# Kernel tuning notes

Hardware: AMD Instinct MI355X
Metric: run time of the kernel (lower is better)

## Reference

```python
import jax
import jax.numpy as jnp
from jax import lax

D_MODEL = 1024
BATCH = 8
SEQ = 2048
DEPTH = 2

N_META = 16
RMS_EPS = 1e-6
LN_EPS = 1e-5
D_A = D_MODEL // 2
D_B = D_MODEL // 2
CONV_A_WIDTH = 31
CONV_B_WIDTH = 3
EVEN_COLS = 2 * D_A + 3 * D_B
HEAD_DIM = 64
N_Q_HEADS = 8
N_KV_HEADS = 2
GQA_GROUP = N_Q_HEADS // N_KV_HEADS
D_ATT = N_Q_HEADS * HEAD_DIM
D_KV = N_KV_HEADS * HEAD_DIM
WINDOW = 128
BLOCK = 128
ROPE_THETA = 10000.0
RWKV_HEAD = 64
D_R = D_MODEL // 2
N_R_HEADS = D_R // RWKV_HEAD
LORA_W = 64
LORA_A = 64
LORA_G = 128
RWKV_GN_EPS = 64e-5
ATT_COLS = D_ATT + 2 * D_KV
RWKV_COLS = 3 * D_R + LORA_W + LORA_A + LORA_G
ODD_COLS = ATT_COLS + RWKV_COLS
D_FF = 2816
FF_CONV_WIDTH = 3
NEG_INF = -1e30


def rms_norm(x, g):
    xf = x.astype(jnp.float32)
    y = xf * lax.rsqrt(jnp.mean(xf * xf, axis=-1, keepdims=True) + RMS_EPS)
    return (y * g.astype(jnp.float32)).astype(x.dtype)


def layer_norm(x, g, b):
    xf = x.astype(jnp.float32)
    mu = jnp.mean(xf, axis=-1, keepdims=True)
    var = jnp.mean(jnp.square(xf - mu), axis=-1, keepdims=True)
    y = (xf - mu) * lax.rsqrt(var + LN_EPS)
    return (y * g.astype(jnp.float32) + b.astype(jnp.float32)).astype(x.dtype)


def causal_dwconv(x, w):
    k_width, ch = w.shape
    return lax.conv_general_dilated(
        x, w[:, None, :].astype(x.dtype), window_strides=(1,),
        padding=[(k_width - 1, 0)], dimension_numbers=('NWC', 'WIO', 'NWC'),
        feature_group_count=ch)


def rope(x, pos):
    half = x.shape[-1] // 2
    inv = ROPE_THETA ** (-jnp.arange(half, dtype=jnp.float32) / half)
    ang = pos.astype(jnp.float32)[:, None] * inv[None, :]
    cos = jnp.cos(ang)[None, :, None, :]
    sin = jnp.sin(ang)[None, :, None, :]
    xf = x.astype(jnp.float32)
    x1, x2 = xf[..., :half], xf[..., half:]
    return jnp.concatenate([x1 * cos - x2 * sin, x2 * cos + x1 * sin], axis=-1).astype(x.dtype)


def conformer_conv_group(a_val, a_gate, conv_w, ln_g, ln_b):
    u = a_val * jax.nn.sigmoid(a_gate)
    u = causal_dwconv(u, conv_w)
    return jax.nn.silu(layer_norm(u, ln_g, ln_b))


def short_conv_group(gate_b, gate_c, x_in, conv_w):
    return gate_b * causal_dwconv(gate_c * x_in, conv_w)


def even_mixer(h, w_in, conv_a, ln_a_g, ln_a_b, conv_b, w_out):
    p = h @ w_in
    a_val, a_gate, g_b, g_c, x_in = jnp.split(
        p, [D_A, 2 * D_A, 2 * D_A + D_B, 2 * D_A + 2 * D_B], axis=-1)
    y = jnp.concatenate([conformer_conv_group(a_val, a_gate, conv_a, ln_a_g, ln_a_b),
                         short_conv_group(g_b, g_c, x_in, conv_b)], axis=-1)
    return y @ w_out


def swa_sink_attention(q, k, v, sinks):
    bsz, t_len = q.shape[:2]
    pad = BLOCK - N_META
    t_pad = t_len + pad
    nb = t_pad // BLOCK
    padt = lambda z: jnp.pad(z, ((0, 0), (pad, 0), (0, 0), (0, 0)))
    qb = padt(q).reshape(bsz, nb, BLOCK, N_KV_HEADS, GQA_GROUP, HEAD_DIM)
    kb = padt(k).reshape(bsz, nb, BLOCK, N_KV_HEADS, HEAD_DIM)
    vb = padt(v).reshape(bsz, nb, BLOCK, N_KV_HEADS, HEAD_DIM)

    def band(z):
        prev = jnp.pad(z, ((0, 0), (1, 0), (0, 0), (0, 0), (0, 0)))[:, :-1]
        return jnp.concatenate([prev, z], axis=2)

    k_band, v_band = band(kb), band(vb)
    k_meta, v_meta = k[:, :N_META], v[:, :N_META]
    scale = HEAD_DIM ** -0.5
    s_band = jnp.einsum('bnqkgd,bnskd->bnkgqs', qb, k_band).astype(jnp.float32) * scale
    s_meta = jnp.einsum('bnqkgd,bmkd->bnkgqm', qb, k_meta).astype(jnp.float32) * scale

    blk0 = jnp.arange(nb)[:, None] * BLOCK
    t_pos = blk0 + jnp.arange(BLOCK)[None, :]
    s_pos = blk0 - BLOCK + jnp.arange(2 * BLOCK)[None, :]
    dist = t_pos[:, :, None] - s_pos[:, None, :]
    band_ok = (s_pos[:, None, :] >= BLOCK) & (dist >= 0) & (dist < WINDOW)
    meta_ok = (pad + jnp.arange(N_META))[None, None, :] <= t_pos[:, :, None]
    s_band = jnp.where(band_ok[None, :, None, None], s_band, NEG_INF)
    s_meta = jnp.where(meta_ok[None, :, None, None], s_meta, NEG_INF)
    s_sink = jnp.broadcast_to(
        sinks.astype(jnp.float32).reshape(1, 1, N_KV_HEADS, GQA_GROUP, 1, 1),
        s_band.shape[:-1] + (1,))
    prob = jax.nn.softmax(jnp.concatenate([s_band, s_meta, s_sink], axis=-1), axis=-1)
    p_band = prob[..., :2 * BLOCK].astype(v.dtype)
    p_meta = prob[..., 2 * BLOCK:2 * BLOCK + N_META].astype(v.dtype)
    out = (jnp.einsum('bnkgqs,bnskd->bnqkgd', p_band, v_band)
           + jnp.einsum('bnkgqm,bmkd->bnqkgd', p_meta, v_meta))
    return out.reshape(bsz, t_pad, D_ATT)[:, pad:]


def wkv7_scan(r, w, k, v, a, b):
    bsz, _, nh, n = r.shape

    def step(s, inp):
        r_t, w_t, k_t, v_t, a_t, b_t = inp
        sa = jnp.einsum('bhij,bhj->bhi', s, a_t)
        s = s * w_t[:, :, None, :] + sa[..., None] * b_t[:, :, None, :] + v_t[..., None] * k_t[:, :, None, :]
        return s, jnp.einsum('bhij,bhj->bhi', s, r_t)

    xs = tuple(jnp.moveaxis(z, 1, 0) for z in (r, w, k, v, a, b))
    s0 = jnp.zeros((bsz, nh, n, n), jnp.float32)
    _, y = lax.scan(step, s0, xs)
    return jnp.moveaxis(y, 0, 1)


def rwkv7_group(pr, mu, w0, w2, a0, a2, g2, k_k, k_a, r_k, lnx_g, lnx_b):
    f32 = jnp.float32
    bsz, t_len, _ = pr.shape
    pr = pr.astype(f32)
    prev = jnp.pad(pr, ((0, 0), (1, 0), (0, 0)))[:, :-1]
    pr = pr + (prev - pr) * mu.astype(f32)
    r, k, v, wd, ad, gd = jnp.split(
        pr, [D_R, 2 * D_R, 3 * D_R, 3 * D_R + LORA_W, 3 * D_R + LORA_W + LORA_A], axis=-1)
    w_log = -jax.nn.softplus(-(w0.astype(f32) + jnp.tanh(wd) @ w2.astype(f32))) - 0.5
    decay = jnp.exp(-jnp.exp(w_log))
    alpha = jax.nn.sigmoid(a0.astype(f32) + ad @ a2.astype(f32))
    g = jax.nn.sigmoid(gd) @ g2.astype(f32)
    heads = lambda z: z.reshape(bsz, t_len, N_R_HEADS, RWKV_HEAD)
    kk = heads(k * k_k.astype(f32))
    kk = kk / jnp.maximum(jnp.sqrt(jnp.sum(kk * kk, axis=-1, keepdims=True)), 1e-12)
    k = k * (1.0 + (alpha - 1.0) * k_a.astype(f32))
    r_h, k_h, v_h, a_h = heads(r), heads(k), heads(v), heads(alpha)
    y = wkv7_scan(r_h, heads(decay), k_h, v_h, -kk, kk * a_h)
    mean = jnp.mean(y, axis=-1, keepdims=True)
    var = jnp.mean(jnp.square(y - mean), axis=-1, keepdims=True)
    y = ((y - mean) * lax.rsqrt(var + RWKV_GN_EPS)).reshape(bsz, t_len, D_R)
    y = y * lnx_g.astype(f32) + lnx_b.astype(f32)
    bonus = jnp.sum(r_h * k_h * r_k.astype(f32), axis=-1, keepdims=True) * v_h
    y = y + bonus.reshape(bsz, t_len, D_R)
    return y * g


def odd_mixer(h, w_in, sinks, mu, w0, w2, a0, a2, g2, k_k, k_a, r_k, lnx_g, lnx_b, w_out):
    bsz, t_len, _ = h.shape
    p = h @ w_in
    q = p[..., :D_ATT].reshape(bsz, t_len, N_Q_HEADS, HEAD_DIM)
    k = p[..., D_ATT:D_ATT + D_KV].reshape(bsz, t_len, N_KV_HEADS, HEAD_DIM)
    v = p[..., D_ATT + D_KV:ATT_COLS].reshape(bsz, t_len, N_KV_HEADS, HEAD_DIM)
    pos = jnp.arange(t_len)
    y_att = swa_sink_attention(rope(q, pos), rope(k, pos), v, sinks)
    y_rwkv = rwkv7_group(p[..., ATT_COLS:], mu, w0, w2, a0, a2, g2, k_k, k_a, r_k, lnx_g, lnx_b)
    y = jnp.concatenate([y_att.astype(h.dtype), y_rwkv.astype(h.dtype)], axis=-1)
    return y @ w_out


def conv_glu(h, w_up, conv_w, conv_b, w_down):
    u = h @ w_up
    gate, val = u[..., :D_FF], u[..., D_FF:]
    gate = causal_dwconv(gate, conv_w) + conv_b.astype(h.dtype)
    return (jax.nn.silu(gate) * val) @ w_down


def setup_inputs(seed: int = 0) -> dict:
    key = jax.random.key(seed)
    ks = iter(jax.random.split(key, 32))
    f32 = jnp.float32
    nrm = lambda shape, s: jax.random.normal(next(ks), shape, f32) * s
    uni = lambda shape, lo, hi: jax.random.uniform(next(ks), shape, f32, lo, hi)
    ne = (DEPTH + 1) // 2
    no = DEPTH // 2
    return {
        'x': nrm((BATCH, SEQ, D_MODEL), 1.0),
        'meta_tokens': nrm((N_META, D_MODEL), 1.0),
        'norm_mix': 1.0 + nrm((DEPTH, D_MODEL), 0.02),
        'norm_ffn': 1.0 + nrm((DEPTH, D_MODEL), 0.02),
        'norm_final': 1.0 + nrm((D_MODEL,), 0.02),
        'ev_w_in': nrm((ne, D_MODEL, EVEN_COLS), D_MODEL ** -0.5),
        'ev_conv_a': nrm((ne, CONV_A_WIDTH, D_A), CONV_A_WIDTH ** -0.5),
        'ev_ln_a_g': 1.0 + nrm((ne, D_A), 0.02),
        'ev_ln_a_b': nrm((ne, D_A), 0.02),
        'ev_conv_b': nrm((ne, CONV_B_WIDTH, D_B), CONV_B_WIDTH ** -0.5),
        'ev_w_out': nrm((ne, D_A + D_B, D_MODEL), (D_A + D_B) ** -0.5),
        'od_w_in': nrm((no, D_MODEL, ODD_COLS), D_MODEL ** -0.5),
        'od_sinks': nrm((no, N_Q_HEADS), 0.5),
        'od_mu': uni((no, RWKV_COLS), 0.0, 1.0),
        'od_w0': uni((no, D_R), -6.0, -1.0),
        'od_w2': nrm((no, LORA_W, D_R), 0.1),
        'od_a0': nrm((no, D_R), 0.1),
        'od_a2': nrm((no, LORA_A, D_R), 0.1),
        'od_g2': nrm((no, LORA_G, D_R), LORA_G ** -0.5),
        'od_k_k': 0.85 + nrm((no, D_R), 0.02),
        'od_k_a': 1.0 + nrm((no, D_R), 0.02),
        'od_r_k': nrm((no, N_R_HEADS, RWKV_HEAD), 0.1),
        'od_lnx_g': 1.0 + nrm((no, D_R), 0.02),
        'od_lnx_b': nrm((no, D_R), 0.02),
        'od_w_out': nrm((no, D_ATT + D_R, D_MODEL), (D_ATT + D_R) ** -0.5),
        'ff_w_up': nrm((DEPTH, D_MODEL, 2 * D_FF), D_MODEL ** -0.5),
        'ff_conv': nrm((DEPTH, FF_CONV_WIDTH, D_FF), FF_CONV_WIDTH ** -0.5),
        'ff_conv_b': nrm((DEPTH, D_FF), 0.02),
        'ff_w_down': nrm((DEPTH, D_FF, D_MODEL), D_FF ** -0.5),
    }


def reference(x, meta_tokens, norm_mix, norm_ffn, norm_final,
              ev_w_in, ev_conv_a, ev_ln_a_g, ev_ln_a_b, ev_conv_b, ev_w_out,
              od_w_in, od_sinks, od_mu, od_w0, od_w2, od_a0, od_a2, od_g2,
              od_k_k, od_k_a, od_r_k, od_lnx_g, od_lnx_b, od_w_out,
              ff_w_up, ff_conv, ff_conv_b, ff_w_down):
    bsz = x.shape[0]
    meta = jnp.broadcast_to(meta_tokens[None].astype(x.dtype), (bsz, N_META, D_MODEL))
    h = jnp.concatenate([meta, x], axis=1)
    for i in range(DEPTH):
        hn = rms_norm(h, norm_mix[i])
        j = i // 2
        if i % 2 == 0:
            h = h + even_mixer(hn, ev_w_in[j], ev_conv_a[j], ev_ln_a_g[j], ev_ln_a_b[j],
                               ev_conv_b[j], ev_w_out[j])
        else:
            h = h + odd_mixer(hn, od_w_in[j], od_sinks[j], od_mu[j], od_w0[j], od_w2[j],
                              od_a0[j], od_a2[j], od_g2[j], od_k_k[j], od_k_a[j], od_r_k[j],
                              od_lnx_g[j], od_lnx_b[j], od_w_out[j])
        h = h + conv_glu(rms_norm(h, norm_ffn[i]), ff_w_up[i], ff_conv[i], ff_conv_b[i], ff_w_down[i])
    return rms_norm(h, norm_final)[:, N_META:]
```

## Files before the change

kernel.hip:

```cpp
#include <hip/hip_runtime.h>
#include <hip/hip_cooperative_groups.h>
#include <cstdio>
#include <cstdint>
namespace cg = cooperative_groups;

#ifndef MK_N_LAUNCHES
#define MK_N_LAUNCHES 1
#endif

constexpr int NB = 8, SEQ = 2048, NMETA = 16, TT = SEQ + NMETA, DM = 1024;
constexpr int MR = NB * SEQ;
constexpr int MP = MR + 256;
constexpr int DFF = 2816, FCH = 1408;
constexpr int NIN = 2560;
constexpr int PRW = 1792;

constexpr size_t EO_PART = (size_t)1 << 20, EO_HM = (size_t)89 << 20, EO_EDGE_G = EO_HM + (size_t)MP * DFF * 2, EO_EDGE_V = EO_EDGE_G + (size_t)65 * 2 * DFF * 4, EO_HALO = EO_EDGE_V + (size_t)65 * 2 * DFF * 4;
namespace pg8 {
#define PG8_LAS __attribute__((address_space(3)))
typedef unsigned short bf16_t;
typedef short bf16x8 __attribute__((ext_vector_type(8)));
typedef float f32x4 __attribute__((ext_vector_type(4)));
typedef unsigned u32x4 __attribute__((ext_vector_type(4)));
constexpr int BM = 256, BK = 64, HALF = 128, HTB = HALF * BK * 2  , STAGE_BYTES = 8 * HTB, NXCD = 8, WGM = 8;

__host__ __device__ __forceinline__ int lds_byte(int r, int c) { const int st = (r >> 4) * 2 + (c >> 5), rr = r & 15, cc = c & 31, ob = rr * 64 + cc * 2; return st * 1024 + (ob ^ (((ob >> 9) & 1) << 5)); }
__host__ __device__ __forceinline__ void stage_rc(int b, int& R, int& C) { const int st = b / 1024, sb = b % 1024, swz = sb ^ (((sb >> 9) & 1) << 5); R = (st >> 1) * 16 + swz / 64; C = (st & 1) * 32 + (swz % 64) / 2; }
__host__ __device__ __forceinline__ int perm32(int rho) { const int n = rho >> 4, i = rho & 15; return 8 * (i >> 2) + 4 * n + (i & 3); }

struct Unit { int pm, pn; };
struct Gemm { const bf16_t* A; const bf16_t* Bt; int M, N, K, lda, ldb; };

struct StaticOrder {
    int nM, nN, nwg, G, c;
    __host__ __device__ void init(int M, int N, int G_, int c_) { nM = M / BM; nN = N / BM; nwg = nM * nN; G = G_; c = c_; }
    __host__ __device__ bool next(int i, Unit& u) const {
        const long L = (long)i * G + c; if (L >= nwg) return false;
        int wgid = (int)L; { const int q = nwg / NXCD, r = nwg % NXCD, xcd = wgid % NXCD, off = wgid / NXCD; wgid = (xcd < r ? xcd * (q + 1) : r * (q + 1) + (xcd - r) * q) + off; }
        const int nig = WGM * nN, gid = wgid / nig, fm = gid * WGM, gsz = (nM - fm) < WGM ? (nM - fm) : WGM;
        u.pm = fm + ((wgid % nig) % gsz); u.pn = (wgid % nig) / gsz; return true;
    }
    __device__ __forceinline__ void a_ready(const Unit&) const {}
    __device__ __forceinline__ void done(const Unit&) const {}
};

__device__ __forceinline__ unsigned cvt_pk_bf16(float lo, float hi) { unsigned r; asm volatile("v_cvt_pk_bf16_f32 %0, %1, %2" : "=v"(r) : "v"(lo), "v"(hi)); return r; }
__device__ __forceinline__ u32x4 pack8(const f32x4 a, const f32x4 b) { u32x4 w; w.x = cvt_pk_bf16(a[0], a[1]); w.y = cvt_pk_bf16(a[2], a[3]); w.z = cvt_pk_bf16(b[0], b[1]); w.w = cvt_pk_bf16(b[2], b[3]); return w; }
__device__ __forceinline__ float sigmoidf_(float x) { return __builtin_amdgcn_rcpf(1.0f + __expf(-x)); }
__device__ __forceinline__ f32x4 sig4(const f32x4 x) { return (f32x4){sigmoidf_(x[0]), sigmoidf_(x[1]), sigmoidf_(x[2]), sigmoidf_(x[3])}; }
__device__ __forceinline__ float row_rstd(const float* part, int row) {
    const f32x4* p = (const f32x4*)(part + (size_t)row * 16); const f32x4 a = p[0], b = p[1], c = p[2], d = p[3];
    const float s = ((a[0] + a[1]) + (a[2] + a[3])) + ((b[0] + b[1]) + (b[2] + b[3])) + ((c[0] + c[1]) + (c[2] + c[3])) + ((d[0] + d[1]) + (d[2] + d[3]));
    return rsqrtf(s * (1.0f / 1024.0f) + 1e-6f);
}
__device__ __forceinline__ int tpos_of_row(int row) { return row < MR ? (NMETA + (row & (SEQ - 1))) : (row < MR + NMETA ? row - MR : 0); }

struct EpiIn0 {
    static constexpr bool PERM = true, AFTER_DRAIN = false;
    bf16_t* U; bf16_t* WC; bf16_t* GB; const float* part;
    __device__ __forceinline__ void operator()(const f32x4 (&acc)[2][2][4][2], const Unit& u, int wr, int wc, int fr, int fq) const {
        const int row0 = u.pm * BM + wr * 64 + fr;
#pragma unroll
        for (int ai = 0; ai < 2; ++ai)
#pragma unroll
            for (int m = 0; m < 4; ++m) {
                const int row = row0 + ai * HALF + m * 16; const float rs = row_rstd(part, row);
                if (u.pn < 8) {
                    bf16_t* dst = (u.pn < 4 ? U : WC) + (size_t)row * 512 + (u.pn & 3) * 128 + wc * 32 + 8 * fq;
                    const f32x4 a0 = acc[ai][0][m][0] * rs, a1 = acc[ai][0][m][1] * rs, b0 = acc[ai][1][m][0] * rs, b1 = acc[ai][1][m][1] * rs;
                    f32x4 o0, o1;
                    if (u.pn < 4) { o0 = a0 * sig4(b0); o1 = a1 * sig4(b1); } else { o0 = a0 * b0; o1 = a1 * b1; }
                    *(u32x4*)dst = pack8(o0, o1);
                } else {
#pragma unroll
                    for (int bj = 0; bj < 2; ++bj) { bf16_t* dst = GB + (size_t)row * 512 + (u.pn - 8) * 256 + bj * HALF + wc * 32 + 8 * fq;
                        *(u32x4*)dst = pack8(acc[ai][bj][m][0] * rs, acc[ai][bj][m][1] * rs); }
                }
            }
    }
};
struct EpiRes {
    static constexpr bool PERM = true, AFTER_DRAIN = false;
    const float* base; float* out; float* hmeta; bf16_t* Abuf; float* part; int mode; int in_nat, out_nat;
    __device__ __forceinline__ void operator()(const f32x4 (&acc)[2][2][4][2], const Unit& u, int wr, int wc, int fr, int fq) const {
        const size_t tb = (size_t)(u.pm * 4 + u.pn) * 65536; const int wl = ((wr * 4 + wc) * 64 + fq * 16 + fr) * 8;
#pragma unroll
        for (int ai = 0; ai < 2; ++ai)
#pragma unroll
            for (int m = 0; m < 4; ++m) {
                const int lr = wr * 64 + fr + ai * HALF + m * 16, row = u.pm * BM + lr; float ss = 0.f;
#pragma unroll
                for (int bj = 0; bj < 2; ++bj) { const int col = u.pn * BM + bj * HALF + wc * 32 + 8 * fq;
                    const size_t nat = (size_t)row * DM + col, blk = tb + (size_t)(((ai * 4 + m) * 2 + bj) * 4096) + wl;
                    const float* ip = base + (in_nat ? nat : blk); float* op = out + (out_nat ? nat : blk);
                    f32x4 h0 = *(const f32x4*)ip, h1 = *(const f32x4*)(ip + 4);
                    h0 += acc[ai][bj][m][0]; h1 += acc[ai][bj][m][1];
                    *(f32x4*)op = h0; *(f32x4*)(op + 4) = h1;
                    if (mode) { ss += (h0[0] * h0[0] + h0[1] * h0[1]) + (h0[2] * h0[2] + h0[3] * h0[3]) + (h1[0] * h1[0] + h1[1] * h1[1]) + (h1[2] * h1[2] + h1[3] * h1[3]);
                        *(u32x4*)(Abuf + (size_t)row * DM + col) = pack8(h0, h1); } }
                if (mode) { ss += __shfl_xor(ss, 16); ss += __shfl_xor(ss, 32); if (fq == 0) part[(size_t)row * 16 + u.pn * 4 + wc] = ss; }
            }
    }
};
__device__ __forceinline__ float dpp_ror1(float x) { return __builtin_bit_cast(float, __builtin_amdgcn_update_dpp(0, __builtin_bit_cast(int, x), 0x121, 0xF, 0xF, false)); }
__device__ __forceinline__ float dpp_ror2(float x) { return __builtin_bit_cast(float, __builtin_amdgcn_update_dpp(0, __builtin_bit_cast(int, x), 0x122, 0xF, 0xF, false)); }
__device__ __forceinline__ f32x4 ror1_4(const f32x4 v) { return (f32x4){dpp_ror1(v[0]), dpp_ror1(v[1]), dpp_ror1(v[2]), dpp_ror1(v[3])}; }
__device__ __forceinline__ f32x4 ror2_4(const f32x4 v) { return (f32x4){dpp_ror2(v[0]), dpp_ror2(v[1]), dpp_ror2(v[2]), dpp_ror2(v[3])}; }
__device__ __forceinline__ f32x4 silu4(const f32x4 z) { return z * sig4(z); }
struct EpiUpConv {
    static constexpr bool PERM = true, AFTER_DRAIN = false;
    unsigned char* ws; const float* cw; const float* cb;
    __device__ __forceinline__ void operator()(const f32x4 (&acc)[2][2][4][2], const Unit& u, int wr, int wc, int fr, int fq) const {
        bf16_t* HM = (bf16_t*)(ws + EO_HM); float* EDGE_G = (float*)(ws + EO_EDGE_G); float* EDGE_V = (float*)(ws + EO_EDGE_V); float* HALO = (float*)(ws + EO_HALO); const float* part = (const float*)(ws + EO_PART);
        const int c0 = u.pn * 128 + wc * 32 + 8 * fq, row0 = u.pm * BM + wr * 64 + fr;
        PG8_LAS f32x4* X = (PG8_LAS f32x4*)131072;
        if (fr >= 14) {
#pragma unroll
            for (int ai = 0; ai < 2; ++ai) { const float rs = row_rstd(part, row0 + ai * HALF + 48); const int sidx = ((((2 * ai + wr) * 2 + (fr - 14)) * 4 + wc) * 4 + fq) * 2; X[sidx] = acc[ai][0][3][0] * rs; X[sidx + 1] = acc[ai][0][3][1] * rs;
                if (ai == 1 && u.pm < 64 && wr == 1) { float* hp = HALO + ((size_t)(u.pm * 2 + (fr - 14))) * 2816 + c0; *(f32x4*)hp = acc[1][0][3][0] * rs; *(f32x4*)(hp + 4) = acc[1][0][3][1] * rs; } }
            if (u.pm == 64 && wr == 0) { const float rs = row_rstd(part, row0); float* hp = HALO + ((size_t)(64 * 2 + (fr - 14))) * 2816 + c0; *(f32x4*)hp = acc[0][0][0][0] * rs; *(f32x4*)(hp + 4) = acc[0][0][0][1] * rs; }
        }
        asm volatile("s_waitcnt lgkmcnt(0)\n\ts_barrier" ::: "memory");
        const f32x4 w0a = *(const f32x4*)(cw + c0), w0b = *(const f32x4*)(cw + c0 + 4), w1a = *(const f32x4*)(cw + 2816 + c0), w1b = *(const f32x4*)(cw + 2816 + c0 + 4),
                    w2a = *(const f32x4*)(cw + 5632 + c0), w2b = *(const f32x4*)(cw + 5632 + c0 + 4), bba = *(const f32x4*)(cb + c0), bbb = *(const f32x4*)(cb + c0 + 4);
#pragma unroll
        for (int ai = 0; ai < 2; ++ai) {
            const int sg = 2 * ai + wr;
            f32x4 x15a = (f32x4){0.f, 0.f, 0.f, 0.f}, x15b = x15a, x14a = x15a, x14b = x15a;
            if (sg > 0 && fr < 2) { const int b15 = ((((sg - 1) * 2 + 1) * 4 + wc) * 4 + fq) * 2, b14 = ((((sg - 1) * 2 + 0) * 4 + wc) * 4 + fq) * 2; x15a = X[b15]; x15b = X[b15 + 1]; x14a = X[b14]; x14b = X[b14 + 1]; }
            f32x4 q1a = x15a, q1b = x15b, q2a = x14a, q2b = x14b;
#pragma unroll
            for (int m = 0; m < 4; ++m) {
                const int row = row0 + ai * HALF + m * 16; const float rs = row_rstd(part, row);
                const f32x4 ga = acc[ai][0][m][0] * rs, gb = acc[ai][0][m][1] * rs;
                const f32x4 r1a = ror1_4(ga), r1b = ror1_4(gb), r2a = ror2_4(ga), r2b = ror2_4(gb);
                f32x4 p1a = r1a, p1b = r1b, p2a = r2a, p2b = r2b;
                if (m > 0) { if (fr < 1) { p1a = q1a; p1b = q1b; } if (fr < 2) { p2a = q2a; p2b = q2b; } }
                else { if (fr == 0) { p1a = x15a; p1b = x15b; p2a = x14a; p2b = x14b; } else if (fr == 1) { p2a = x15a; p2b = x15b; } }
                q1a = r1a; q1b = r1b; q2a = r2a; q2b = r2b;
                const f32x4 va = acc[ai][1][m][0] * rs, vb = acc[ai][1][m][1] * rs;
                if (sg == 0 && m == 0 && fr < 2) {
                    float* eg = EDGE_G + ((size_t)(u.pm * 2 + fr)) * 2816 + c0; float* ev = EDGE_V + ((size_t)(u.pm * 2 + fr)) * 2816 + c0;
                    *(f32x4*)eg = ga; *(f32x4*)(eg + 4) = gb; *(f32x4*)ev = va; *(f32x4*)(ev + 4) = vb;
                } else {
                    const f32x4 za = w0a * p2a + w1a * p1a + w2a * ga + bba, zb = w0b * p2b + w1b * p1b + w2b * gb + bbb;
                    *(u32x4*)(HM + (size_t)row * 2816 + c0) = pack8(silu4(za) * va, silu4(zb) * vb);
                }
                asm volatile("" ::: "memory");
            }
        }
    }
};
struct EpiIn1 {
    static constexpr bool PERM = true, AFTER_DRAIN = false;
    bf16_t* Q; bf16_t* KB; bf16_t* VB; bf16_t* PR; const float* part; const float* ropec; const float* ropes;
    __device__ __forceinline__ void operator()(const f32x4 (&acc)[2][2][4][2], const Unit& u, int wr, int wc, int fr, int fq) const {
        const int row0 = u.pm * BM + wr * 64 + fr;
#pragma unroll
        for (int ai = 0; ai < 2; ++ai)
#pragma unroll
            for (int m = 0; m < 4; ++m) {
                const int row = row0 + ai * HALF + m * 16; const float rs = row_rstd(part, row);
                if (u.pn >= 3) {
#pragma unroll
                    for (int bj = 0; bj < 2; ++bj) *(u32x4*)(PR + (size_t)row * PRW + (u.pn - 3) * 256 + bj * HALF + wc * 32 + 8 * fq) = pack8(acc[ai][bj][m][0] * rs, acc[ai][bj][m][1] * rs);
                } else {
                    const f32x4 a0 = acc[ai][0][m][0] * rs, a1 = acc[ai][0][m][1] * rs, b0 = acc[ai][1][m][0] * rs, b1 = acc[ai][1][m][1] * rs;
                    if (u.pn == 2 && wc >= 2) {
                        bf16_t* dst = VB + (size_t)row * 128 + (wc - 2) * 64 + 8 * fq;
                        *(u32x4*)dst = pack8(a0, a1); *(u32x4*)(dst + 32) = pack8(b0, b1);
                    } else {
                        const int t = tpos_of_row(row);
                        const f32x4 c0 = *(const f32x4*)(ropec + t * 32 + 8 * fq), c1 = *(const f32x4*)(ropec + t * 32 + 8 * fq + 4);
                        const f32x4 s0 = *(const f32x4*)(ropes + t * 32 + 8 * fq), s1 = *(const f32x4*)(ropes + t * 32 + 8 * fq + 4);
                        const f32x4 x0 = a0 * c0 - b0 * s0, x1 = a1 * c1 - b1 * s1, y0 = b0 * c0 + a0 * s0, y1 = b1 * c1 + a1 * s1;
                        bf16_t* dst = (u.pn == 2) ? KB + (size_t)row * 128 + wc * 64 + 8 * fq : Q + (size_t)row * 512 + (u.pn * 4 + wc) * 64 + 8 * fq;
                        *(u32x4*)dst = pack8(x0, x1); *(u32x4*)(dst + 32) = pack8(y0, y1);
                    }
                }
            }
    }
};

template <class Epi, class Sched, bool ALIGN_EPI = false, bool SP2 = false, int CK = 0, int CLDA = 0, int CLDB = 0>
__device__ __forceinline__ void gemm_phase(PG8_LAS unsigned char* lds, const Gemm g, const Sched& S, const Epi& E, const int tid_in) {
    int tid_ = tid_in; asm volatile("" : "+v"(tid_));
    const int tid = tid_, wid = __builtin_amdgcn_readfirstlane(tid >> 6), lane = tid & 63, wr = wid >> 2, wc = wid & 3, fr = lane & 15, fq = lane >> 4;
    const int K = CK ? CK : g.K, nt = K / BK; const int lda_ = CLDA ? CLDA : g.lda, ldb_ = CLDB ? CLDB : g.ldb;
    unsigned voffA[2], voffB[2];
#pragma unroll
    for (int i = 0; i < 2; ++i) { int R, C; stage_rc(tid * 16 + i * 8192, R, C); const int Rb = Epi::PERM ? ((R & ~31) + perm32(R & 31)) : R;
        voffA[i] = (unsigned)(R * lda_ + C) * 2u; voffB[i] = (unsigned)(Rb * ldb_ + C) * 2u; }
    const size_t kstep = (size_t)(BK * 2);
    const size_t hstepA = (size_t)HALF * lda_ * 2, hstepB = (size_t)HALF * ldb_ * 2;
    const size_t tstepA = 2 * hstepA, tstepB = 2 * hstepB;
    const unsigned ldsw = (unsigned)wid * 1024u;
    const int aoff = lds_byte(wr * 64 + fr, fq * 8), boff = lds_byte(wc * 32 + fr, fq * 8);
#define PG8_SA(b, h) (((b) * 2 + (h)) * HTB)
#define PG8_SB(b, h) ((4 + (b) * 2 + (h)) * HTB)
#define PG8_STAGE(bufoff, gbase, voff) do { _Pragma("unroll") for (int _i = 0; _i < 2; ++_i) \
        __builtin_amdgcn_global_load_lds((const unsigned*)((const char*)(gbase) + (voff)[_i]), (PG8_LAS unsigned*)(lds + (bufoff) + ldsw + _i * 8192), 16, 0, 0); } while (0)
#define PG8_LDA(dst, b, h) do { _Pragma("unroll") for (int m = 0; m < 4; ++m) _Pragma("unroll") for (int k = 0; k < 2; ++k) dst[m][k] = *(const PG8_LAS bf16x8*)(lds + PG8_SA(b, h) + aoff + m * 2048 + k * 1024); } while (0)
#define PG8_LDB(dst, b, h) do { _Pragma("unroll") for (int n = 0; n < 2; ++n) _Pragma("unroll") for (int k = 0; k < 2; ++k) dst[n][k] = *(const PG8_LAS bf16x8*)(lds + PG8_SB(b, h) + boff + n * 2048 + k * 1024); } while (0)
#define PG8_MMA(ai, bj, At, Bt) do { __builtin_amdgcn_s_setprio(1); _Pragma("unroll") for (int m = 0; m < 4; ++m) _Pragma("unroll") for (int n = 0; n < 2; ++n) _Pragma("unroll") for (int k = 0; k < 2; ++k) \
        acc[ai][bj][m][n] = __builtin_amdgcn_mfma_f32_16x16x32_bf16(Bt[n][k], At[m][k], acc[ai][bj][m][n], 0, 0, 0); __builtin_amdgcn_s_setprio(0); } while (0)
#define PG8_WAIT_V(n) asm volatile("s_waitcnt vmcnt(" #n ")" ::: "memory")
#define PG8_WAIT_L(n) asm volatile("s_waitcnt lgkmcnt(" #n ")" ::: "memory")
#define PG8_BAR __builtin_amdgcn_s_barrier()
#define PG8_SCHED __builtin_amdgcn_sched_barrier(0)
    Unit cur, nxt; int ui = 0;
    if (!S.next(0, cur)) return;
    f32x4 acc[2][2][4][2];
#pragma unroll
    for (int a = 0; a < 2; ++a)
#pragma unroll
        for (int b = 0; b < 2; ++b)
#pragma unroll
            for (int m = 0; m < 4; ++m)
#pragma unroll
                for (int n = 0; n < 2; ++n) acc[a][b][m][n] = (f32x4){0.f, 0.f, 0.f, 0.f};
    bf16x8 At[4][2], B0[2][2], B1[2][2];
    const char* cA = (const char*)g.A + (size_t)cur.pm * tstepA; const char* cB = (const char*)g.Bt + (size_t)cur.pn * tstepB;
    S.a_ready(cur);
    if constexpr (SP2) {
        PG8_STAGE(PG8_SB(0, 0), cB, voffB); PG8_STAGE(PG8_SB(0, 1), cB + hstepB, voffB); PG8_STAGE(PG8_SA(0, 0), cA, voffA); PG8_STAGE(PG8_SA(0, 1), cA + hstepA, voffA);
        if (wr == 1) PG8_BAR;
        PG8_WAIT_V(2); PG8_BAR;
        PG8_STAGE(PG8_SB(1, 0), cB + kstep, voffB); PG8_STAGE(PG8_SA(1, 0), cA + kstep, voffA); PG8_STAGE(PG8_SB(1, 1), cB + hstepB + kstep, voffB);
        PG8_WAIT_V(6); PG8_BAR;
    } else {
        PG8_STAGE(PG8_SB(0, 0), cB, voffB); PG8_STAGE(PG8_SA(0, 0), cA, voffA); PG8_STAGE(PG8_SB(0, 1), cB + hstepB, voffB); PG8_STAGE(PG8_SA(0, 1), cA + hstepA, voffA);
        if (wr == 1) PG8_BAR;
        PG8_WAIT_V(4); PG8_BAR;
        PG8_STAGE(PG8_SB(1, 0), cB + kstep, voffB); PG8_STAGE(PG8_SA(1, 0), cA + kstep, voffA); PG8_STAGE(PG8_SB(1, 1), cB + hstepB + kstep, voffB);
        PG8_WAIT_V(6); PG8_BAR;
    }
    for (;;) {
        const bool has_next = S.next(ui + 1, nxt);
        const char* nA = has_next ? (const char*)g.A + (size_t)nxt.pm * tstepA : cA; const char* nB = has_next ? (const char*)g.Bt + (size_t)nxt.pn * tstepB : cB;
        for (int t = 0; t < nt; t += 2) {
            const bool last = (t == nt - 2);
            const char* a1 = cA + (size_t)(t + 1) * kstep;
            const char* a2 = last ? nA : cA + (size_t)(t + 2) * kstep; const char* b2 = last ? nB : cB + (size_t)(t + 2) * kstep;
            const char* a3 = a2 + kstep; const char* b3 = b2 + kstep;
            if (last && has_next) S.a_ready(nxt);
            if constexpr (SP2) {
            PG8_LDB(B0, 0, 0); PG8_LDB(B1, 0, 1); PG8_SCHED; PG8_LDA(At, 0, 0); PG8_STAGE(PG8_SA(1, 1), a1 + hstepA, voffA);
            PG8_WAIT_V(8); PG8_WAIT_L(0); PG8_BAR; PG8_MMA(0, 0, At, B0); PG8_MMA(0, 1, At, B1); PG8_BAR; PG8_SCHED;
            PG8_LDA(At, 0, 1); PG8_STAGE(PG8_SB(0, 0), b2, voffB); PG8_STAGE(PG8_SB(0, 1), b2 + hstepB, voffB); PG8_STAGE(PG8_SA(0, 0), a2, voffA);
            PG8_WAIT_V(8); PG8_WAIT_L(0); PG8_BAR; PG8_MMA(1, 0, At, B0); PG8_MMA(1, 1, At, B1); PG8_BAR; PG8_SCHED;
            PG8_LDB(B0, 1, 0); PG8_LDB(B1, 1, 1); PG8_SCHED; PG8_LDA(At, 1, 0); PG8_STAGE(PG8_SA(0, 1), a2 + hstepA, voffA);
            PG8_WAIT_V(8); PG8_WAIT_L(0); PG8_BAR; PG8_MMA(0, 0, At, B0); PG8_MMA(0, 1, At, B1); PG8_BAR; PG8_SCHED;
            PG8_LDA(At, 1, 1); PG8_STAGE(PG8_SB(1, 0), b3, voffB); PG8_STAGE(PG8_SB(1, 1), b3 + hstepB, voffB); PG8_STAGE(PG8_SA(1, 0), a3, voffA);
            PG8_WAIT_V(8); PG8_WAIT_L(0); PG8_BAR; PG8_MMA(1, 0, At, B0); PG8_MMA(1, 1, At, B1); PG8_BAR; PG8_SCHED;
            } else {
            PG8_LDB(B0, 0, 0); PG8_SCHED; PG8_LDA(At, 0, 0); PG8_STAGE(PG8_SA(1, 1), a1 + hstepA, voffA);
            PG8_WAIT_L(8); PG8_BAR; PG8_WAIT_L(0); PG8_MMA(0, 0, At, B0); PG8_BAR; PG8_SCHED;
            PG8_LDB(B1, 0, 1); PG8_STAGE(PG8_SB(0, 0), b2, voffB);
            PG8_BAR; PG8_WAIT_L(0); PG8_MMA(0, 1, At, B1); PG8_BAR;
            PG8_LDA(At, 0, 1); PG8_STAGE(PG8_SA(0, 0), a2, voffA);
            PG8_BAR; PG8_WAIT_L(0); PG8_MMA(1, 0, At, B0); PG8_BAR; PG8_SCHED;
            PG8_STAGE(PG8_SB(0, 1), b2 + hstepB, voffB);
            PG8_WAIT_V(6); PG8_BAR; PG8_MMA(1, 1, At, B1); PG8_BAR;
            PG8_LDB(B0, 1, 0); PG8_SCHED; PG8_LDA(At, 1, 0); PG8_STAGE(PG8_SA(0, 1), a2 + hstepA, voffA);
            PG8_WAIT_L(8); PG8_BAR; PG8_WAIT_L(0); PG8_MMA(0, 0, At, B0); PG8_BAR; PG8_SCHED;
            PG8_LDB(B1, 1, 1); PG8_STAGE(PG8_SB(1, 0), b3, voffB);
            PG8_BAR; PG8_WAIT_L(0); PG8_MMA(0, 1, At, B1); PG8_BAR;
            PG8_LDA(At, 1, 1); PG8_STAGE(PG8_SA(1, 0), a3, voffA);
            PG8_BAR; PG8_WAIT_L(0); PG8_MMA(1, 0, At, B0); PG8_BAR; PG8_SCHED;
            PG8_STAGE(PG8_SB(1, 1), b3 + hstepB, voffB);
            PG8_WAIT_V(6); PG8_BAR; PG8_MMA(1, 1, At, B1); PG8_BAR;
            }
        }
        if constexpr (ALIGN_EPI) { if (wr == 0) PG8_BAR; }
        if constexpr (!Epi::AFTER_DRAIN) { E(acc, cur, wr, wc, fr, fq); S.done(cur); }
        if (!has_next) break;
#pragma unroll
        for (int a = 0; a < 2; ++a)
#pragma unroll
            for (int b = 0; b < 2; ++b)
#pragma unroll
                for (int m = 0; m < 4; ++m)
#pragma unroll
                    for (int n = 0; n < 2; ++n) acc[a][b][m][n] = (f32x4){0.f, 0.f, 0.f, 0.f};
        cur = nxt; cA = nA; cB = nB; ++ui;
        if constexpr (ALIGN_EPI) { if (wr == 1) PG8_BAR; }
    }
    PG8_WAIT_V(0);
    if constexpr (!ALIGN_EPI) { if (wr == 0) PG8_BAR; }
    PG8_BAR;
    if constexpr (Epi::AFTER_DRAIN) { E.fused(acc, cur, wr, wc, fr, fq, lds, wid, lane); S.done(cur); }
#undef PG8_SA
#undef PG8_SB
#undef PG8_STAGE
#undef PG8_LDA
#undef PG8_LDB
#undef PG8_MMA
#undef PG8_WAIT_V
#undef PG8_WAIT_L
#undef PG8_BAR
#undef PG8_SCHED
}
}

constexpr int NWAVES = 8, NTHR = 512;
constexpr int LDS_BYTES = 147456;
#define GAS __attribute__((address_space(1)))
#define LAS __attribute__((address_space(3)))
typedef unsigned short bf16;
typedef unsigned v4u __attribute__((ext_vector_type(4)));
typedef unsigned v2u __attribute__((ext_vector_type(2)));
typedef float f32x4 __attribute__((ext_vector_type(4)));
typedef float f32x2 __attribute__((ext_vector_type(2)));
typedef float f32x16 __attribute__((ext_vector_type(16)));
typedef short bf16x8 __attribute__((ext_vector_type(8)));
typedef short s16x4 __attribute__((ext_vector_type(4)));

constexpr size_t MiB = 1u << 20;
constexpr size_t WS_CTL = 0;
constexpr size_t WS_PART = 1 * MiB;
constexpr size_t WS_ROPE = 3 * MiB;
constexpr size_t WS_HMETA = 4 * MiB;
constexpr size_t WS_LORA = 5 * MiB;
constexpr size_t WS_W = 6 * MiB;
constexpr size_t W_IN0 = WS_W, W_OUT0 = W_IN0 + (size_t)NIN * DM * 2, W_UP0 = W_OUT0 + (size_t)DM * DM * 2, W_DN0 = W_UP0 + (size_t)2 * DFF * DM * 2,
                 W_IN1 = W_DN0 + (size_t)DM * DFF * 2, W_OUT1 = W_IN1 + (size_t)NIN * DM * 2, W_UP1 = W_OUT1 + (size_t)DM * DM * 2, W_DN1 = W_UP1 + (size_t)2 * DFF * DM * 2,
                 W_END = W_DN1 + (size_t)DM * DFF * 2;
constexpr size_t WS_A = 56 * MiB;
constexpr size_t WS_R = 89 * MiB;
static_assert(W_END <= WS_A && WS_A + (size_t)MP * DM * 2 <= WS_R, "ws map");
constexpr size_t R_U = WS_R, R_WC = R_U + (size_t)MP * 512 * 2, R_GB = R_WC + (size_t)MP * 512 * 2, R_Y0 = R_GB + (size_t)MP * 512 * 2;
constexpr size_t R_HM = WS_R, R_EDGE_G = R_HM + (size_t)MP * DFF * 2, R_EDGE_V = R_EDGE_G + (size_t)65 * 2 * DFF * 4, R_HALO = R_EDGE_V + (size_t)65 * 2 * DFF * 4, R_FFN_END = R_HALO + (size_t)65 * 2 * DFF * 4;
constexpr size_t R_Q = WS_R, R_KB = R_Q + (size_t)MP * 512 * 2, R_VB = R_KB + (size_t)MP * 128 * 2, R_PR = R_VB + (size_t)MP * 128 * 2, R_Y1 = R_PR + (size_t)MP * PRW * 2, R_L1_END = R_Y1 + (size_t)MP * DM * 2;
constexpr size_t WS_END = 256 * MiB;
constexpr size_t WS_HFIN = 184 * MiB;
static_assert(EO_PART == WS_PART && EO_HM == R_HM && EO_EDGE_G == R_EDGE_G && EO_EDGE_V == R_EDGE_V && EO_HALO == R_HALO, "epilogue offsets");
static_assert(R_FFN_END <= WS_HFIN && WS_HFIN + (size_t)MR * DM * 4 <= WS_END, "final stream buffer");
static_assert(R_FFN_END <= WS_END && R_L1_END <= WS_END && R_Y0 + (size_t)MP * DM * 2 <= WS_END, "ws map 2");

#define LDS_WAIT() asm volatile("s_waitcnt lgkmcnt(0)" ::: "memory")
__device__ __forceinline__ unsigned f2bf(float f) { unsigned u = __builtin_bit_cast(unsigned, f); return (u + 0x7fffu + ((u >> 16) & 1u)) >> 16; }
__device__ __forceinline__ unsigned pk2(float lo, float hi) { return f2bf(lo) | (f2bf(hi) << 16); }
__device__ __forceinline__ float bf2f(unsigned short v) { return __builtin_bit_cast(float, (unsigned)v << 16); }
__device__ __forceinline__ float bflo(unsigned w) { return __builtin_bit_cast(float, w << 16); }
__device__ __forceinline__ float bfhi(unsigned w) { return __builtin_bit_cast(float, w & 0xffff0000u); }
__device__ __forceinline__ float sigm(float x) { return __builtin_amdgcn_rcpf(1.0f + __expf(-x)); }
__device__ __forceinline__ float dppf(float x, int ctrl_sel) {
    const int v = __builtin_bit_cast(int, x); int r;
    if (ctrl_sel == 0) r = __builtin_amdgcn_update_dpp(v, v, 0xB1, 0xF, 0xF, false);
    else if (ctrl_sel == 1) r = __builtin_amdgcn_update_dpp(v, v, 0x4E, 0xF, 0xF, false);
    else if (ctrl_sel == 2) r = __builtin_amdgcn_update_dpp(v, v, 0x141, 0xF, 0xF, false);
    else r = __builtin_amdgcn_update_dpp(v, v, 0x140, 0xF, 0xF, false);
    return __builtin_bit_cast(float, r);
}
__device__ __forceinline__ float sum16(float x) { x += dppf(x, 0); x += dppf(x, 1); x += dppf(x, 2); x += dppf(x, 3); return x; }

__device__ __forceinline__ void sum16x2(float& x0, float& x1) {
    asm volatile("s_nop 1\n\t"
        "v_add_f32_dpp %0, %0, %0 quad_perm:[1,0,3,2] row_mask:0xf bank_mask:0xf\n\t"
        "v_add_f32_dpp %1, %1, %1 quad_perm:[1,0,3,2] row_mask:0xf bank_mask:0xf\n\t"
        "s_nop 0\n\t"
        "v_add_f32_dpp %0, %0, %0 quad_perm:[2,3,0,1] row_mask:0xf bank_mask:0xf\n\t"
        "v_add_f32_dpp %1, %1, %1 quad_perm:[2,3,0,1] row_mask:0xf bank_mask:0xf\n\t"
        "s_nop 0\n\t"
        "v_add_f32_dpp %0, %0, %0 row_half_mirror row_mask:0xf bank_mask:0xf\n\t"
        "v_add_f32_dpp %1, %1, %1 row_half_mirror row_mask:0xf bank_mask:0xf\n\t"
        "s_nop 0\n\t"
        "v_add_f32_dpp %0, %0, %0 row_mirror row_mask:0xf bank_mask:0xf\n\t"
        "v_add_f32_dpp %1, %1, %1 row_mirror row_mask:0xf bank_mask:0xf\n\t"
        "s_nop 1"
        : "+v"(x0), "+v"(x1));
}
__device__ __forceinline__ float sum32(float x) { x = sum16(x); x += __shfl_xor(x, 16); return x; }
__device__ __forceinline__ float wave_sum(float v) {
#pragma unroll
    for (int o = 1; o < 64; o <<= 1) v += __shfl_xor(v, o);
    return v;
}
__device__ __forceinline__ int row_of(int b, int t) { return t >= NMETA ? b * SEQ + (t - NMETA) : MR + t; }


#define XB_TMO      128
#define XB_XCNT(j)  (256  + 64 * (j))
#define XB_XSUB(j)  (1280 + 64 * (j))
#define XB_XGEN(j)  (2304 + 64 * (j))
#define XB_TOP      3328
#define XB_TOPGEN   3392
#define XCD_BAR_WORDS 3456
#define XB_SPIN_CAP (1u << 18)
constexpr int LDSCTL_OFF = 147328, MISC_OFF = LDSCTL_OFF;
__device__ __forceinline__ unsigned xb_ld(unsigned* p)              { return __hip_atomic_load(p, __ATOMIC_RELAXED, __HIP_MEMORY_SCOPE_AGENT); }
__device__ __forceinline__ unsigned xb_add(unsigned* p, unsigned v) { return __hip_atomic_fetch_add(p, v, __ATOMIC_RELAXED, __HIP_MEMORY_SCOPE_AGENT); }
__device__ __forceinline__ unsigned xb_xcc_id() { return (unsigned)__builtin_amdgcn_s_getreg((3 << 11) | 20) & 0xFu; }
#define XB_SPIN(cond, bar) do { unsigned _sp = 0; while (cond) { __builtin_amdgcn_s_sleep(1); \
    if ((++_sp & 255u) == 0u) { if (xb_ld(&(bar)[XB_TMO])) break; if (_sp > XB_SPIN_CAP) { atomicAdd(&(bar)[XB_TMO], 1u); break; } } } } while (0)
__device__ __forceinline__ void xcd_barrier_complete(unsigned* bar, unsigned x, unsigned& nloc, unsigned& nx) {
    const unsigned G = gridDim.x * gridDim.y * gridDim.z;
    unsigned sum, cnt, mine, sp = 0u;
    for (;;) {
        sum = 0u; cnt = 0u; mine = 0u;
#pragma unroll
        for (unsigned j = 0; j < 16; ++j) { const unsigned c = xb_ld(&bar[XB_XCNT(j)]); sum += c; cnt += (c > 0u) ? 1u : 0u; mine = (j == x) ? c : mine; }
        if (sum == G) break;
        __builtin_amdgcn_s_sleep(1);
        if ((++sp & 255u) == 0u) { if (xb_ld(&bar[XB_TMO])) break; if (sp > XB_SPIN_CAP) { atomicAdd(&bar[XB_TMO], 1u); break; } }
    }
    nloc = mine > 0u ? mine : 1u; nx = cnt > 0u ? cnt : 1u;
}
__device__ __forceinline__ void xcd_barrier(unsigned* bar, volatile LAS unsigned* st, bool t0) {
    asm volatile("s_waitcnt vmcnt(0)" ::: "memory");
    __syncthreads();
    if (t0) {
        const unsigned x = xb_xcc_id();
        __builtin_amdgcn_s_waitcnt(0);
        unsigned nloc = st[0], nx = st[1];
        if (nloc == 0u) { xcd_barrier_complete(bar, x, nloc, nx); st[0] = nloc; st[1] = nx; }
        const unsigned old = xb_add(&bar[XB_XSUB(x)], 1u);
        const unsigned gen = old / nloc;
        if (old + 1u == (gen + 1u) * nloc) {
            __builtin_amdgcn_fence(__ATOMIC_RELEASE, "agent");
            asm volatile("s_waitcnt vmcnt(0)" ::: "memory");
            const unsigned og = xb_add(&bar[XB_TOP], 1u);
            const unsigned tg = og / nx;
            if (og + 1u == (tg + 1u) * nx) xb_add(&bar[XB_TOPGEN], 1u);
            else XB_SPIN(xb_ld(&bar[XB_TOPGEN]) == tg, bar);
            __builtin_amdgcn_fence(__ATOMIC_ACQUIRE, "agent");
            xb_add(&bar[XB_XGEN(x)], 1u);
            asm volatile("s_waitcnt vmcnt(0)" ::: "memory");
        } else {
            XB_SPIN(xb_ld(&bar[XB_XGEN(x)]) == gen, bar);
            __builtin_amdgcn_fence(__ATOMIC_ACQUIRE, "agent");
            asm volatile("s_waitcnt vmcnt(0)" ::: "memory");
        }
    }
    __syncthreads();
}

struct Args { const float* in[29]; float* out; unsigned char* ws; int ph_lo, ph_hi; };
typedef const __attribute__((address_space(4))) Args CArgs;

struct Frame {
    LAS unsigned char* lds; int tid, lane, wave, G, wg;
    float* out; unsigned char* ws;
};

__device__ __forceinline__ int colmap(int kind, int d) {
    if (kind == 0) return d;
    const int tile = d >> 8, bj = (d >> 7) & 1, cc = d & 127;
    if (kind == 1) {
        if (tile < 4) return (bj ? 512 : 0) + 128 * tile + cc;
        if (tile < 8) return (bj ? 2048 : 1536) + 128 * (tile - 4) + cc;
        return 1024 + (d - 2048);
    }
    if (kind == 2) return (bj ? DFF : 0) + 128 * tile + cc;
    const int w = cc >> 5, dd = cc & 31;
    if (tile < 2) return 64 * (4 * tile + w) + 32 * bj + dd;
    if (tile == 2) return (w < 2 ? 512 + 64 * w : 640 + 64 * (w - 2)) + 32 * bj + dd;
    return d;
}
__device__ __forceinline__ void p0_transpose_item(const float* W, int K, int N, bf16* WT, const float* gvec, int kind, LAS float* scr, int item, int nblk, int lane) {
    const int kb = item / nblk, db = item % nblk, k0 = 64 * kb, d0 = 32 * db, n0 = colmap(kind, d0);
#pragma unroll 8
    for (int i = 0; i < 32; ++i) { const int kk = 2 * i + (lane >> 5); float v = W[(size_t)(k0 + kk) * N + n0 + (lane & 31)]; if (gvec) v *= gvec[k0 + kk]; scr[kk * 33 + (lane & 31)] = v; }
    LDS_WAIT(); asm volatile("" ::: "memory");
    const int c = lane & 7;
#pragma unroll
    for (int j = 0; j < 4; ++j) { const int n = (lane >> 3) + 8 * j; const LAS float* s = scr + (8 * c) * 33 + n;
        v4u o; o.x = pk2(s[0 * 33], s[1 * 33]); o.y = pk2(s[2 * 33], s[3 * 33]); o.z = pk2(s[4 * 33], s[5 * 33]); o.w = pk2(s[6 * 33], s[7 * 33]);
        *(GAS v4u*)(WT + (size_t)(d0 + n) * K + k0 + 8 * c) = o; }
    LDS_WAIT(); asm volatile("" ::: "memory");
}
__device__ __forceinline__ void p0_job(Frame& F, LAS float* scr, int gw, int NGW, int& base, const float* W, int K, int N, size_t dst, const float* g, int kind) {
    const int nblk = N / 32, nitems = (K / 64) * nblk;
    int it = gw - (base % NGW); if (it < 0) it += NGW;
    for (; it < nitems; it += NGW) p0_transpose_item(W, K, N, (bf16*)(F.ws + dst), g, kind, scr, it, nblk, F.lane);
    base += nitems;
}
__device__ __forceinline__ void p0_prologue(Frame& F, CArgs& A) {
    LAS float* scr = (LAS float*)(F.lds + F.wave * 16384);
    const int gw = F.wg * NWAVES + F.wave, NGW = F.G * NWAVES, lane = F.lane;
    unsigned char* ws = F.ws;
    const float* norm_mix = A.in[2]; const float* norm_ffn = A.in[3];
    int base = 0;
    p0_job(F, scr, gw, NGW, base, A.in[5], DM, NIN, W_IN0, norm_mix, 1);
    p0_job(F, scr, gw, NGW, base, A.in[10], DM, DM, W_OUT0, nullptr, 0);
    p0_job(F, scr, gw, NGW, base, A.in[25], DM, 2 * DFF, W_UP0, norm_ffn, 2);
    p0_job(F, scr, gw, NGW, base, A.in[28], DFF, DM, W_DN0, nullptr, 0);
    p0_job(F, scr, gw, NGW, base, A.in[11], DM, NIN, W_IN1, norm_mix + DM, 3);
    p0_job(F, scr, gw, NGW, base, A.in[24], DM, DM, W_OUT1, nullptr, 0);
    p0_job(F, scr, gw, NGW, base, A.in[25] + (size_t)DM * 2 * DFF, DM, 2 * DFF, W_UP1, norm_ffn + DM, 2);
    p0_job(F, scr, gw, NGW, base, A.in[28] + (size_t)DFF * DM, DFF, DM, W_DN1, nullptr, 0);
    p0_job(F, scr, gw, NGW, base, A.in[15], 64, 512, WS_LORA, nullptr, 0);
    p0_job(F, scr, gw, NGW, base, A.in[17], 64, 512, WS_LORA + 512 * 64 * 2, nullptr, 0);
    p0_job(F, scr, gw, NGW, base, A.in[18], 128, 512, WS_LORA + 2 * 512 * 64 * 2, nullptr, 0);
    const float* x = A.in[0]; const float* meta = A.in[1];
    bf16* A0 = (bf16*)(ws + WS_A); float* part = (float*)(ws + WS_PART); float* hmeta = (float*)(ws + WS_HMETA);
    for (int row = gw; row < MP; row += NGW) {
        float* pp = part + (size_t)row * 16;
        if (row < MR + NMETA) {
            const float* src = row < MR ? x + (size_t)row * DM : meta + (size_t)(row - MR) * DM;
            float ss = 0.f;
#pragma unroll
            for (int j = 0; j < 4; ++j) { const f32x4 v = *(const GAS f32x4*)(src + j * 256 + lane * 4); ss += (v[0] * v[0] + v[1] * v[1]) + (v[2] * v[2] + v[3] * v[3]);
                v2u o; o.x = pk2(v[0], v[1]); o.y = pk2(v[2], v[3]); *(GAS v2u*)(A0 + (size_t)row * DM + j * 256 + lane * 4) = o;
                if (row >= MR) *(GAS f32x4*)(hmeta + (size_t)(row - MR) * DM + j * 256 + lane * 4) = v; }
            ss = wave_sum(ss);
            if (lane < 16) pp[lane] = lane == 0 ? ss : 0.f;
        } else {
            if (lane < 16) pp[lane] = 0.f;
#pragma unroll
            for (int j = 0; j < 4; ++j) { float zf; asm volatile("v_mov_b32 %0, 0" : "=v"(zf)); *(GAS f32x4*)(hmeta + (size_t)(row - MR) * DM + j * 256 + lane * 4) = (f32x4){zf, zf, zf, zf}; }
        }
    }
    float* rc = (float*)(ws + WS_ROPE); float* rsn = rc + TT * 32;
    for (int i = gw * 64 + lane; i < TT * 32; i += NGW * 64) {
        const int t = i >> 5, d = i & 31;
        const float inv = exp2f(-(float)d * (13.287712379549449f / 32.0f));
        const float ang = (float)t * inv;
        const float rev = ang * 0.15915494309189535f; const float a = (rev - floorf(rev)) * 6.283185307179586f;
        rc[i] = __cosf(a); rsn[i] = __sinf(a);
    }
}

__device__ __forceinline__ void conv0_phase(Frame& F, CArgs& A) {
    const bf16* U = (const bf16*)(F.ws + R_U); const bf16* WC = (const bf16*)(F.ws + R_WC); const bf16* GB = (const bf16*)(F.ws + R_GB); bf16* Y0 = (bf16*)(F.ws + R_Y0);
    const float* conv_a = A.in[6]; const float* ln_g = A.in[7]; const float* ln_b = A.in[8]; const float* conv_b = A.in[9];
    const int half = F.tid >> 8, ht = F.tid & 255, c0 = 2 * ht;
    LAS float* tile = (LAS float*)(F.lds + half * 40960);
    LAS float* stats = (LAS float*)(F.lds + half * 40960 + 32768);
    float wa[31][2];
#pragma unroll
    for (int j = 0; j < 31; ++j) { const f32x2 w = *(const f32x2*)(conv_a + j * 512 + c0); wa[j][0] = w.x; wa[j][1] = w.y; }
    float wb[3][2];
#pragma unroll
    for (int j = 0; j < 3; ++j) { const f32x2 w = *(const f32x2*)(conv_b + j * 512 + c0); wb[j][0] = w.x; wb[j][1] = w.y; }
    const f32x2 lg = *(const f32x2*)(ln_g + c0), lb = *(const f32x2*)(ln_b + c0);
    const int NU = NB * 128 + 1;
    const int nhu = 2 * F.G;
    for (int u0 = 0; u0 < NU; u0 += nhu) {
        const int u = u0 + F.wg * 2 + half; const bool act = u < NU;
        int b = 0, t0 = 0; if (act) { if (u == NB * 128) { b = 0; t0 = 0; } else { b = u >> 7; t0 = 16 + 16 * (u & 127); } }
        if (act) {
            unsigned uin[46];
#pragma unroll
            for (int i = 0; i < 46; ++i) { const int t = t0 - 30 + i; uin[i] = t >= 0 ? *(const unsigned*)(U + (size_t)row_of(b, t) * 512 + c0) : 0u; }
#pragma unroll
            for (int o = 0; o < 16; ++o) { float a0 = 0.f, a1 = 0.f;
#pragma unroll
                for (int j = 0; j < 31; ++j) { a0 += wa[j][0] * bflo(uin[o + j]); a1 += wa[j][1] * bfhi(uin[o + j]); }
                *(LAS f32x2*)(tile + o * 512 + c0) = (f32x2){a0, a1}; }
        }
        __syncthreads();
        if (act) {
            const int tok = ht >> 4, q = ht & 15; float s = 0.f, ss = 0.f;
#pragma unroll
            for (int i = 0; i < 8; ++i) { const f32x4 v = *(const LAS f32x4*)(tile + tok * 512 + i * 64 + q * 4); s += (v[0] + v[1]) + (v[2] + v[3]); ss += (v[0] * v[0] + v[1] * v[1]) + (v[2] * v[2] + v[3] * v[3]); }
            s = sum16(s); ss = sum16(ss);
            if (q == 0) { const float mu = s * (1.f / 512.f); float var = ss * (1.f / 512.f) - mu * mu; var = var < 0.f ? 0.f : var; stats[tok * 2] = mu; stats[tok * 2 + 1] = rsqrtf(var + 1e-5f); }
        }
        __syncthreads();
        if (act) {
            unsigned win[18];
#pragma unroll
            for (int i = 0; i < 18; ++i) { const int t = t0 - 2 + i; win[i] = t >= 0 ? *(const unsigned*)(WC + (size_t)row_of(b, t) * 512 + c0) : 0u; }
#pragma unroll
            for (int o = 0; o < 16; ++o) {
                const int row = row_of(b, t0 + o);
                const f32x2 v = *(const LAS f32x2*)(tile + o * 512 + c0); const float mu = stats[o * 2], rs = stats[o * 2 + 1];
                float y0 = (v.x - mu) * rs * lg.x + lb.x, y1 = (v.y - mu) * rs * lg.y + lb.y; y0 *= sigm(y0); y1 *= sigm(y1);
                *(unsigned*)(Y0 + (size_t)row * DM + c0) = pk2(y0, y1);
                float z0 = 0.f, z1 = 0.f;
#pragma unroll
                for (int j = 0; j < 3; ++j) { z0 += wb[j][0] * bflo(win[o + j]); z1 += wb[j][1] * bfhi(win[o + j]); }
                const unsigned gbv = *(const unsigned*)(GB + (size_t)row * 512 + c0);
                *(unsigned*)(Y0 + (size_t)row * DM + 512 + c0) = pk2(z0 * bflo(gbv), z1 * bfhi(gbv));
            }
        }
        __syncthreads();
    }
}

__device__ __forceinline__ void ffn_fix_phase(Frame& F, CArgs& A, int layer) {
    bf16* HM = (bf16*)(F.ws + R_HM); const float* EG = (const float*)(F.ws + R_EDGE_G); const float* EV = (const float*)(F.ws + R_EDGE_V); const float* HL = (const float*)(F.ws + R_HALO);
    const float* cw = A.in[26] + (size_t)layer * 3 * DFF; const float* cb = A.in[27] + (size_t)layer * DFF;
    const int NIT = 65 * 2 * (DFF / 4);
    for (int it = F.wg * NTHR + F.tid; it < NIT; it += F.G * NTHR) {
        const int c = (it % (DFF / 4)) * 4, pl = it / (DFF / 4), pm = pl >> 1, lr = pl & 1;
        const f32x4 g0 = *(const f32x4*)(EG + (size_t)(pm * 2 + lr) * DFF + c), v = *(const f32x4*)(EV + (size_t)(pm * 2 + lr) * DFF + c);
        f32x4 a254 = (f32x4){0.f, 0.f, 0.f, 0.f}, a255 = a254;
        if (pm < 64) { const int src = (pm & 7) == 0 ? 64 : pm - 1; a254 = *(const f32x4*)(HL + (size_t)(src * 2 + 0) * DFF + c); a255 = *(const f32x4*)(HL + (size_t)(src * 2 + 1) * DFF + c); }
        const f32x4 g1 = lr == 0 ? a255 : *(const f32x4*)(EG + (size_t)(pm * 2) * DFF + c), g2 = lr == 0 ? a254 : a255;
        const f32x4 z = *(const f32x4*)(cw + c) * g2 + *(const f32x4*)(cw + DFF + c) * g1 + *(const f32x4*)(cw + 2 * DFF + c) * g0 + *(const f32x4*)(cb + c);
        const f32x4 o = z * (f32x4){sigm(z[0]), sigm(z[1]), sigm(z[2]), sigm(z[3])} * v;
        v2u ov; ov.x = pk2(o[0], o[1]); ov.y = pk2(o[2], o[3]);
        *(v2u*)(HM + (size_t)(pm * 256 + lr) * DFF + c) = ov;
    }
}

__device__ __forceinline__ int crow(int r, int hi) { return (r & 3) + 8 * (r >> 2) + 4 * hi; }
constexpr int ATT_KS = 72, ATT_VS = 232, ATT_K_BYTES = 224 * ATT_KS * 2;
__device__ __forceinline__ void attn_unit(Frame& F, const float* sinks, int b, int kvh, int qb) {
    const bf16* Q = (const bf16*)(F.ws + R_Q); const bf16* KB = (const bf16*)(F.ws + R_KB); const bf16* VB = (const bf16*)(F.ws + R_VB); bf16* Y1 = (bf16*)(F.ws + R_Y1);
    LAS bf16* Ks = (LAS bf16*)F.lds; LAS bf16* Vt = (LAS bf16*)(F.lds + ATT_K_BYTES);
    const int tid = F.tid, lane = F.lane, wave = F.wave, g = wave >> 1, half = wave & 1, qh = kvh * 4 + g, qi = lane & 31, hi = lane >> 5;
    const bool meta = qb < 0; const int q0 = meta ? 0 : 64 * qb;
#pragma unroll
    for (int i = 0; i < 4; ++i) {
        const int id = tid + 512 * i, key = id >> 3, ch = id & 7;
        if (key < 224) {
            int row = -1;
            if (key < 192) { const int sp = q0 - 128 + key; if (!meta && sp >= 0) row = b * SEQ + sp; }
            else if (key < 208) row = MR + (key - 192);
            v4u kv = (v4u){0u, 0u, 0u, 0u}, vv = (v4u){0u, 0u, 0u, 0u};
            if (row >= 0) { kv = *(const v4u*)(KB + (size_t)row * 128 + kvh * 64 + ch * 8); vv = *(const v4u*)(VB + (size_t)row * 128 + kvh * 64 + ch * 8); }
            *(LAS v4u*)(Ks + key * ATT_KS + ch * 8) = kv;
#pragma unroll
            for (int e = 0; e < 4; ++e) { Vt[(ch * 8 + 2 * e) * ATT_VS + key] = (bf16)(vv[e] & 0xffffu); Vt[(ch * 8 + 2 * e + 1) * ATT_VS + key] = (bf16)(vv[e] >> 16); }
        }
    }
    __syncthreads();
    int qrow; if (meta) { const int m = 32 * half + qi; qrow = MR + (m < NMETA ? m : NMETA - 1); } else qrow = b * SEQ + q0 + 32 * half + qi;
    bf16x8 qr[4];
#pragma unroll
    for (int k4 = 0; k4 < 4; ++k4) qr[k4] = *(const bf16x8*)(Q + (size_t)qrow * 512 + qh * 64 + 16 * k4 + 8 * hi);
    f32x16 sc[6];
#pragma unroll
    for (int i = 0; i < 6; ++i) {
        const int t = i < 5 ? half + i : 6;
        f32x16 a = (f32x16){0.f,0.f,0.f,0.f,0.f,0.f,0.f,0.f,0.f,0.f,0.f,0.f,0.f,0.f,0.f,0.f};
#pragma unroll
        for (int k4 = 0; k4 < 4; ++k4) { const bf16x8 kf = *(const LAS bf16x8*)(Ks + (32 * t + qi) * ATT_KS + 16 * k4 + 8 * hi); a = __builtin_amdgcn_mfma_f32_32x32x16_bf16(kf, qr[k4], a, 0, 0, 0); }
        sc[i] = a;
    }
    const float sink = sinks[qh]; float mx = sink;
    const int mq = 32 * half + qi;
#pragma unroll
    for (int i = 0; i < 6; ++i)
#pragma unroll
        for (int r = 0; r < 16; ++r) {
            const int kr = crow(r, hi); bool ok;
            if (i < 5) { const int dist = 128 - 32 * i + qi - kr; const int sp = q0 - 128 + 32 * (half + i) + kr; ok = !meta && dist >= 0 && dist < 128 && sp >= 0; }
            else ok = kr < NMETA && (!meta || kr <= mq);
            const float v = ok ? sc[i][r] * 0.125f : -1e30f; sc[i][r] = v; mx = fmaxf(mx, v);
        }
    mx = fmaxf(mx, __shfl_xor(mx, 32));
    float ls = 0.f;
#pragma unroll
    for (int i = 0; i < 6; ++i)
#pragma unroll
        for (int r = 0; r < 16; ++r) { const float p = __expf(sc[i][r] - mx); sc[i][r] = p; ls += p; }
    ls += __shfl_xor(ls, 32); ls += __expf(sink - mx);
    const float inv = 1.0f / ls;
    f32x16 o[2];
    o[0] = (f32x16){0.f,0.f,0.f,0.f,0.f,0.f,0.f,0.f,0.f,0.f,0.f,0.f,0.f,0.f,0.f,0.f}; o[1] = o[0];
#pragma unroll
    for (int i = 0; i < 6; ++i) {
        const int t = i < 5 ? half + i : 6;
#pragma unroll
        for (int s2 = 0; s2 < 2; ++s2) {
            v4u pw; pw.x = pg8::cvt_pk_bf16(sc[i][8 * s2 + 0], sc[i][8 * s2 + 1]); pw.y = pg8::cvt_pk_bf16(sc[i][8 * s2 + 2], sc[i][8 * s2 + 3]);
            pw.z = pg8::cvt_pk_bf16(sc[i][8 * s2 + 4], sc[i][8 * s2 + 5]); pw.w = pg8::cvt_pk_bf16(sc[i][8 * s2 + 6], sc[i][8 * s2 + 7]);
            const bf16x8 pa = __builtin_bit_cast(bf16x8, pw);
#pragma unroll
            for (int dt = 0; dt < 2; ++dt) {
                const LAS bf16* vp = Vt + (dt * 32 + qi) * ATT_VS + 32 * t + 16 * s2 + 4 * hi;
                const v2u lo = *(const LAS v2u*)vp, hh = *(const LAS v2u*)(vp + 8);
                const v4u vw = (v4u){lo.x, lo.y, hh.x, hh.y};
                o[dt] = __builtin_amdgcn_mfma_f32_32x32x16_bf16(pa, __builtin_bit_cast(bf16x8, vw), o[dt], 0, 0, 0);
            }
        }
    }
#pragma unroll
    for (int r = 0; r < 16; ++r) {
        const int qq = crow(r, hi); const float iv = __shfl(inv, qq);
        int orow; bool ok = true;
        if (meta) { const int m = 32 * half + qq; ok = m < NMETA; orow = MR + m; } else orow = b * SEQ + q0 + 32 * half + qq;
        if (ok) {
            Y1[(size_t)orow * DM + qh * 64 + qi] = (bf16)f2bf(o[0][r] * iv);
            Y1[(size_t)orow * DM + qh * 64 + 32 + qi] = (bf16)f2bf(o[1][r] * iv);
        }
    }
    __syncthreads();
}

constexpr int IMG_PT = 0, IMG_BK = 4096, IMG_VT = 8192, IMG_QT = 10240, IMG_W16 = 11264, IMG_BYTES = 11520;
constexpr int NBLK = 129, NBLK_H1 = 65;
constexpr size_t WS_IMG = 203 * MiB;
constexpr size_t WS_G = WS_A, WS_RK = WS_A + 17 * MiB, WS_ZS = WS_A + 18 * MiB;
static_assert(WS_IMG >= R_L1_END && WS_IMG + (size_t)64 * NBLK_H1 * IMG_BYTES <= WS_END, "image region");
constexpr int P_PRL = 0, P_FW = 0, P_FK = 4096, P_FA = 8192, P_XR = 15616, P_XK = P_XR + 4096, P_FB = P_XK, P_XV = P_XK + 4096, P_WC = P_XV,
              P_TW = P_XV + 4096, P_XA = P_TW + 2304, P_SG = P_XA + 2304, P_E1 = P_TW, P_E2 = P_E1 + 4608, P_LW = P_TW + 9216, P_LA = P_LW + 4096, P_LG = P_LA + 4096,
              P_ATF = P_LW, P_RTF = P_LA, P_M = P_LG + 4096, P_T = P_M + 4608, P_PTF = P_T + 1280, P_QF = P_PTF + 4096, P_IMG = P_QF + 1088,
              PI_PT = 0, PI_BK = 4096, PI_VT = PI_BK + 4608, PI_QT = PI_VT + 2048, PI_W16 = PI_QT + 1024, PI_BYTES = PI_W16 + 256, P_SLOT = P_IMG + PI_BYTES;
constexpr int MS = 36, TS = 20, BKS = 36;
static_assert(2 * P_SLOT + 1792 <= 147328 && (P_SLOT % 16) == 0 && (P_IMG % 16) == 0 && (P_E1 % 16) == 0 && (P_E2 % 16) == 0 && P_SG + 4352 <= P_LW && P_E2 + 4608 <= P_LW && (P_T % 16) == 0 && (P_M % 16) == 0, "prep lds map");
constexpr int PRS = 456;
__device__ __forceinline__ float wsum64(float x) { x = sum16(x); x += __shfl_xor(x, 16); x += __shfl_xor(x, 32); return x; }

__device__ __forceinline__ void rwkv_prep_phase(Frame& F, CArgs& A, int nbase, int cnt) {
    const bf16* PR = (const bf16*)(F.ws + R_PR);
    const bf16* w2t = (const bf16*)(F.ws + WS_LORA); const bf16* a2t = w2t + 512 * 64; const bf16* g2t = a2t + 512 * 64;
    const int tid = F.tid, lane = F.lane, wave = F.wave;
    const int nunits = 64 * cnt;
    if (F.wg >= nunits) return;
    int ld_pr[2], ld_pc[2]; bool ld_ok[2];
#pragma unroll
    for (int i = 0; i < 2; ++i) { const int q = tid + 512 * i; ld_ok[i] = q < 952; ld_pr[i] = ld_ok[i] ? q / 56 : 0; ld_pc[i] = ld_ok[i] ? q % 56 : 0; }
#define PP_BAR() asm volatile("s_waitcnt lgkmcnt(0)\n\ts_barrier" ::: "memory")
#define PP_LOAD(id_, dst) do { const int idc_ = (id_) < nunits ? (id_) : F.wg; const int ch_ = idc_ & 63, n_ = nbase + (idc_ >> 6), b_ = ch_ >> 3, h_ = ch_ & 7; \
        _Pragma("unroll") for (int i_ = 0; i_ < 2; ++i_) { const int pr = ld_pr[i_], pc = ld_pc[i_]; \
            const int col = pc < 8 ? 64 * h_ + 8 * pc : pc < 16 ? 512 + 64 * h_ + 8 * (pc - 8) : pc < 24 ? 1024 + 64 * h_ + 8 * (pc - 16) : 1536 + 8 * (pc - 24); \
            int gr = n_ == 0 ? MR + pr - 1 : n_ == 1 ? (pr == 0 ? MR + NMETA - 1 : b_ * SEQ + pr - 1) : b_ * SEQ + 16 * (n_ - 1) - 1 + pr; \
            const bool zero_ = (n_ == 0 && pr == 0); if (zero_) gr = MR; \
            v4u v_ = *(const v4u*)(PR + (size_t)gr * PRW + col); if (zero_) v_ = (v4u){0u, 0u, 0u, 0u}; dst[i_] = v_; } } while (0)
    v4u pf0[2], pf1[2];
    PP_LOAD(F.wg, pf0); PP_LOAD(F.wg + F.G, pf1);
    int cur_chain = -1;
    LAS float* MU = (LAS float*)(F.lds + 2 * P_SLOT);
    bf16x8 c_bfr[4]; f32x2 c_w0 = (f32x2){0.f, 0.f}, c_a0 = c_w0, c_kk = c_w0, c_ka = c_w0, c_rk = c_w0;
#pragma unroll
    for (int i = 0; i < 4; ++i) c_bfr[i] = (bf16x8){0, 0, 0, 0, 0, 0, 0, 0};
    const int tid_base = tid;
#pragma unroll 1
    for (int id0 = F.wg; id0 < nunits; id0 += 2 * F.G) {
    int tid = tid_base; asm volatile("" : "+v"(tid));
    const int lane = tid & 63, wave = __builtin_amdgcn_readfirstlane(tid >> 6);
    const int tt = tid >> 5, jp = tid & 31, j0 = 2 * jp;
    const int chain = id0 & 63, b = chain >> 3, h = chain & 7, ch0 = 64 * h + j0;
    const bool act1 = id0 + F.G < nunits;
    if (chain != cur_chain) {
        cur_chain = chain;
        const float* mu = A.in[13];
        if (tid < 448) { const int c = tid; const int gcol = c < 64 ? 64 * h + c : c < 128 ? 512 + 64 * h + (c - 64) : c < 192 ? 1024 + 64 * h + (c - 128) : 1536 + (c - 192); MU[c] = mu[gcol]; }
        { const int nb = wave & 3, grp = wave >> 2, ar = lane & 15, ak = 8 * (lane >> 4);
          if (grp == 0) { c_bfr[0] = *(const bf16x8*)(w2t + (size_t)(64 * h + 16 * nb + ar) * 64 + ak); c_bfr[1] = *(const bf16x8*)(w2t + (size_t)(64 * h + 16 * nb + ar) * 64 + 32 + ak);
                          c_bfr[2] = *(const bf16x8*)(a2t + (size_t)(64 * h + 16 * nb + ar) * 64 + ak); c_bfr[3] = *(const bf16x8*)(a2t + (size_t)(64 * h + 16 * nb + ar) * 64 + 32 + ak); }
          else {
#pragma unroll
              for (int k = 0; k < 4; ++k) c_bfr[k] = *(const bf16x8*)(g2t + (size_t)(64 * h + 16 * nb + ar) * 128 + 32 * k + ak); } }
        c_w0 = *(const f32x2*)(A.in[14] + ch0); c_a0 = *(const f32x2*)(A.in[16] + ch0); c_kk = *(const f32x2*)(A.in[19] + ch0); c_ka = *(const f32x2*)(A.in[20] + ch0); c_rk = *(const f32x2*)(A.in[21] + ch0);
    }
#define PP_SLOTS(...) do { _Pragma("unroll") for (int sl = 0; sl < 2; ++sl) { if (sl == 0 || act1) { \
        LAS unsigned char* L = F.lds + sl * P_SLOT; const int n = nbase + ((id0 + sl * F.G) >> 6); const int r0 = n == 0 ? MR : b * SEQ + 16 * (n - 1); (void)L; (void)n; (void)r0; \
        __VA_ARGS__ } } } while (0)
#pragma unroll
    for (int i = 0; i < 2; ++i) if (ld_ok[i]) { *(LAS v4u*)((LAS bf16*)(F.lds + P_PRL) + ld_pr[i] * PRS + 8 * ld_pc[i]) = pf0[i]; *(LAS v4u*)((LAS bf16*)(F.lds + P_SLOT + P_PRL) + ld_pr[i] * PRS + 8 * ld_pc[i]) = pf1[i]; }
    PP_LOAD(id0 + 2 * F.G, pf0); PP_LOAD(id0 + 3 * F.G, pf1);
    PP_BAR();
    PP_SLOTS({
        LAS bf16* PRL = (LAS bf16*)(L + P_PRL); LAS float* XR = (LAS float*)(L + P_XR); LAS float* XK = (LAS float*)(L + P_XK); LAS float* XV = (LAS float*)(L + P_XV);
        LAS bf16* TW = (LAS bf16*)(L + P_TW); LAS bf16* XA = (LAS bf16*)(L + P_XA); LAS bf16* SG = (LAS bf16*)(L + P_SG);
        const int t2 = tid >> 5, l32 = tid & 31;
        _Pragma("unroll") for (int i = 0; i < 7; ++i) {
            const int c = 2 * l32 + 64 * i;
            const unsigned cu = *(const LAS unsigned*)(PRL + (1 + t2) * PRS + c), pv = *(const LAS unsigned*)(PRL + t2 * PRS + c); const f32x2 m2 = *(const LAS f32x2*)(MU + c);
            const float c0_ = bflo(cu), c1_ = bfhi(cu); const float x0 = c0_ + (bflo(pv) - c0_) * m2.x, x1 = c1_ + (bfhi(pv) - c1_) * m2.y;
            if (i == 0) *(LAS f32x2*)(XR + t2 * 64 + 2 * l32) = (f32x2){x0, x1};
            else if (i == 1) *(LAS f32x2*)(XK + t2 * 64 + 2 * l32) = (f32x2){x0, x1};
            else if (i == 2) *(LAS f32x2*)(XV + t2 * 64 + 2 * l32) = (f32x2){x0, x1};
            else if (i == 3) { const float e0 = __expf(2.0f * x0), e1 = __expf(2.0f * x1); *(LAS unsigned*)(TW + t2 * 72 + 2 * l32) = pk2(1.0f - 2.0f * __builtin_amdgcn_rcpf(e0 + 1.0f), 1.0f - 2.0f * __builtin_amdgcn_rcpf(e1 + 1.0f)); }
            else if (i == 4) *(LAS unsigned*)(XA + t2 * 72 + 2 * l32) = pk2(x0, x1);
            else *(LAS unsigned*)(SG + t2 * 136 + 64 * (i - 5) + 2 * l32) = pk2(sigm(x0), sigm(x1));
        }
    });
    PP_BAR();
    PP_SLOTS({
        LAS bf16* TW = (LAS bf16*)(L + P_TW); LAS bf16* XA = (LAS bf16*)(L + P_XA); LAS bf16* SG = (LAS bf16*)(L + P_SG);
        LAS float* LW = (LAS float*)(L + P_LW); LAS float* LA = (LAS float*)(L + P_LA); LAS float* LG = (LAS float*)(L + P_LG);
        const int nb = wave & 3, grp = wave >> 2, ar = lane & 15, ak = 8 * (lane >> 4);
        pg8::f32x4 d0 = (pg8::f32x4){0.f, 0.f, 0.f, 0.f}, d1 = d0;
        if (grp == 0) {
            _Pragma("unroll") for (int k = 0; k < 2; ++k) { const bf16x8 af = *(const LAS bf16x8*)(TW + ar * 72 + 32 * k + ak); d0 = __builtin_amdgcn_mfma_f32_16x16x32_bf16(af, c_bfr[k], d0, 0, 0, 0); }
            _Pragma("unroll") for (int k = 0; k < 2; ++k) { const bf16x8 af = *(const LAS bf16x8*)(XA + ar * 72 + 32 * k + ak); d1 = __builtin_amdgcn_mfma_f32_16x16x32_bf16(af, c_bfr[2 + k], d1, 0, 0, 0); }
            _Pragma("unroll") for (int r = 0; r < 4; ++r) { LW[(4 * (lane >> 4) + r) * 64 + 16 * nb + ar] = d0[r]; LA[(4 * (lane >> 4) + r) * 64 + 16 * nb + ar] = d1[r]; }
        } else {
            _Pragma("unroll") for (int k = 0; k < 4; ++k) { const bf16x8 af = *(const LAS bf16x8*)(SG + ar * 136 + 32 * k + ak); d0 = __builtin_amdgcn_mfma_f32_16x16x32_bf16(af, c_bfr[k], d0, 0, 0, 0); }
            _Pragma("unroll") for (int r = 0; r < 4; ++r) LG[(4 * (lane >> 4) + r) * 64 + 16 * nb + ar] = d0[r];
        }
    });
    PP_BAR();
    PP_SLOTS({
        LAS float* XR = (LAS float*)(L + P_XR); LAS float* XK = (LAS float*)(L + P_XK); LAS float* XV = (LAS float*)(L + P_XV);
        LAS float* LW = (LAS float*)(L + P_LW); LAS float* LA = (LAS float*)(L + P_LA); LAS float* LG = (LAS float*)(L + P_LG);
        LAS float* FW = (LAS float*)(L + P_FW); LAS float* FK = (LAS float*)(L + P_FK); LAS float* FA = (LAS float*)(L + P_FA); LAS float* FB = (LAS float*)(L + P_FB);
        LAS bf16* I_VT = (LAS bf16*)(L + P_IMG + PI_VT);
        const f32x2 lw = *(const LAS f32x2*)(LW + tt * 64 + j0), la = *(const LAS f32x2*)(LA + tt * 64 + j0), lg = *(const LAS f32x2*)(LG + tt * 64 + j0);
        const f32x2 xr = *(const LAS f32x2*)(XR + tt * 64 + j0), xk = *(const LAS f32x2*)(XK + tt * 64 + j0), xv = *(const LAS f32x2*)(XV + tt * 64 + j0);
        const float wd0 = __expf(-0.6065306597126334f * sigm(c_w0.x + lw.x)), wd1 = __expf(-0.6065306597126334f * sigm(c_w0.y + lw.y));
        const float al0 = sigm(c_a0.x + la.x), al1 = sigm(c_a0.y + la.y);
        const float q0 = xk.x * c_kk.x, q1 = xk.y * c_kk.y;
        const float nrm = sum32(q0 * q0 + q1 * q1); const float rn = 1.0f / fmaxf(sqrtf(nrm), 1e-12f);
        const float kk0 = q0 * rn, kk1 = q1 * rn;
        const float kn0 = xk.x * (1.0f + (al0 - 1.0f) * c_ka.x), kn1 = xk.y * (1.0f + (al1 - 1.0f) * c_ka.y);
        const float rkp = sum32(xr.x * kn0 * c_rk.x + xr.y * kn1 * c_rk.y);
        asm volatile("" ::: "memory");
        *(LAS f32x2*)(FW + tt * 64 + j0) = (f32x2){wd0, wd1}; *(LAS f32x2*)(FK + tt * 64 + j0) = (f32x2){kn0, kn1};
        *(LAS f32x2*)(FA + tt * 64 + j0) = (f32x2){-kk0, -kk1}; *(LAS f32x2*)(FB + tt * 64 + j0) = (f32x2){kk0 * al0, kk1 * al1};
        I_VT[j0 * 16 + tt] = (bf16)f2bf(xv.x); I_VT[(j0 + 1) * 16 + tt] = (bf16)f2bf(xv.y);
        if (n > 0 || b == 0) {
            *(unsigned*)((bf16*)(F.ws + WS_G) + (size_t)(r0 + tt) * 512 + ch0) = pk2(lg.x, lg.y);
            if (jp == 0) ((float*)(F.ws + WS_RK))[(size_t)(r0 + tt) * 8 + h] = rkp;
        }
    });
    PP_BAR();
    if (tid < 128) { const int sl = tid >> 6, j = tid & 63; if (sl == 0 || act1) { LAS float* FW = (LAS float*)(F.lds + sl * P_SLOT + P_FW); LAS float* WC = (LAS float*)(F.lds + sl * P_SLOT + P_WC); float wc = 1.0f; float fwv[16];
#pragma unroll
        for (int s = 0; s < 16; ++s) fwv[s] = FW[s * 64 + j];
        __builtin_amdgcn_sched_barrier(0);
#pragma unroll
        for (int s = 0; s < 16; ++s) { wc *= fwv[s]; WC[s * 64 + j] = wc; } } }
    PP_BAR();
    PP_SLOTS({
        LAS float* XR = (LAS float*)(L + P_XR); LAS float* FK = (LAS float*)(L + P_FK); LAS float* FA = (LAS float*)(L + P_FA); LAS float* FB = (LAS float*)(L + P_FB);
        LAS float* WC = (LAS float*)(L + P_WC); LAS bf16* E1 = (LAS bf16*)(L + P_E1); LAS bf16* E2 = (LAS bf16*)(L + P_E2); LAS float* ATF = (LAS float*)(L + P_ATF); LAS float* RTF = (LAS float*)(L + P_RTF);
        LAS bf16* I_BK = (LAS bf16*)(L + P_IMG + PI_BK); LAS float* I_W16 = (LAS float*)(L + P_IMG + PI_W16);
        {
            const int s = tt;
            const f32x2 wcv = *(const LAS f32x2*)(WC + s * 64 + j0); f32x2 wp = (f32x2){1.0f, 1.0f}; if (s > 0) wp = *(const LAS f32x2*)(WC + (s - 1) * 64 + j0);
            const f32x2 fa = *(const LAS f32x2*)(FA + s * 64 + j0), xr = *(const LAS f32x2*)(XR + s * 64 + j0), fb = *(const LAS f32x2*)(FB + s * 64 + j0), fk = *(const LAS f32x2*)(FK + s * 64 + j0);
            const float iw0 = __builtin_amdgcn_rcpf(wcv.x), iw1 = __builtin_amdgcn_rcpf(wcv.y);
            const float at0 = wp.x * fa.x, at1 = wp.y * fa.y, rt0 = wcv.x * xr.x, rt1 = wcv.y * xr.y;
            *(LAS unsigned*)(E1 + s * 72 + j0) = pk2(fb.x * iw0, fb.y * iw1); *(LAS unsigned*)(E1 + (16 + s) * 72 + j0) = pk2(fk.x * iw0, fk.y * iw1);
            *(LAS unsigned*)(E2 + s * 72 + j0) = pk2(at0, at1); *(LAS unsigned*)(E2 + (16 + s) * 72 + j0) = pk2(rt0, rt1);
            *(LAS f32x2*)(ATF + s * 64 + j0) = (f32x2){at0, at1}; *(LAS f32x2*)(RTF + s * 64 + j0) = (f32x2){rt0, rt1};
        }
        {
            const int j = tid & 63, ug = tid >> 6; const float w16 = WC[15 * 64 + j];
            float bw_[2], kw_[2];
            _Pragma("unroll") for (int e = 0; e < 2; ++e) { const int u = 2 * ug + e; const float sc = w16 * __builtin_amdgcn_rcpf(WC[u * 64 + j]); bw_[e] = FB[u * 64 + j] * sc; kw_[e] = FK[u * 64 + j] * sc; }
            *(LAS unsigned*)(I_BK + j * BKS + 2 * ug) = pk2(bw_[0], bw_[1]); *(LAS unsigned*)(I_BK + j * BKS + 16 + 2 * ug) = pk2(kw_[0], kw_[1]);
            if (ug == 0) { const int jt = j >> 5, jj = j & 31, hi_ = (jj >> 2) & 1, r_ = (jj & 3) + 4 * (jj >> 3); I_W16[hi_ * 32 + jt * 16 + r_] = w16; }
        }
    });
    PP_BAR();
    if (wave < 2 && (wave == 0 || act1)) {
        LAS unsigned char* L = F.lds + wave * P_SLOT; LAS bf16* E1 = (LAS bf16*)(L + P_E1); LAS bf16* E2 = (LAS bf16*)(L + P_E2); LAS float* M = (LAS float*)(L + P_M);
        const int m = lane & 31, hh = lane >> 5;
        f32x16 d = (f32x16){0.f,0.f,0.f,0.f,0.f,0.f,0.f,0.f,0.f,0.f,0.f,0.f,0.f,0.f,0.f,0.f};
#pragma unroll
        for (int ks = 0; ks < 4; ++ks) { const bf16x8 af = *(const LAS bf16x8*)(E1 + m * 72 + 16 * ks + 8 * hh), bfv = *(const LAS bf16x8*)(E2 + m * 72 + 16 * ks + 8 * hh); d = __builtin_amdgcn_mfma_f32_32x32x16_bf16(af, bfv, d, 0, 0, 0); }
#pragma unroll
        for (int r = 0; r < 16; ++r) { const int mr = crow(r, hh), nc = m; const int u = mr & 15, s = nc & 15; const bool keep = (nc < 16) ? (u < s) : (u <= s);
            M[mr * MS + nc] = keep ? d[r] : 0.0f; }
    }
    PP_BAR();
    if ((tid & 63) < 16 && tid < 128 && (tid < 64 || act1)) { const int sl = tid >> 6, rr = tid & 15; LAS float* M = (LAS float*)(F.lds + sl * P_SLOT + P_M); LAS float* T = (LAS float*)(F.lds + sl * P_SLOT + P_T);
        float mb[16][16];
#pragma unroll
        for (int s = 1; s < 16; ++s)
#pragma unroll
            for (int u = 0; u < s; ++u) mb[u][s] = M[u * MS + s];
        __builtin_amdgcn_sched_barrier(0);
        float t[16];
#pragma unroll
        for (int s = 0; s < 16; ++s) { float acc = (rr == s) ? 1.0f : 0.0f;
#pragma unroll
            for (int u = 0; u < s; ++u) acc += t[u] * mb[u][s];
            t[s] = acc; }
#pragma unroll
        for (int s = 0; s < 16; ++s) T[rr * TS + s] = t[s]; }
    PP_BAR();
    PP_SLOTS({
        LAS float* ATF = (LAS float*)(L + P_ATF); LAS float* M = (LAS float*)(L + P_M); LAS float* T = (LAS float*)(L + P_T); LAS float* PTF = (LAS float*)(L + P_PTF); LAS float* QF = (LAS float*)(L + P_QF);
        LAS bf16* I_PT = (LAS bf16*)(L + P_IMG + PI_PT); LAS bf16* I_QT = (LAS bf16*)(L + P_IMG + PI_QT);
        if (tid < 128) {
            const int sq = tid >> 4, jq = tid & 15; f32x4 pa = (f32x4){0.f, 0.f, 0.f, 0.f}, pb = pa;
            f32x2 tv_[16]; f32x4 av_[16];
            _Pragma("unroll") for (int u = 0; u < 16; ++u) { tv_[u] = *(const LAS f32x2*)(T + u * TS + 2 * sq); av_[u] = *(const LAS f32x4*)(ATF + u * 64 + 4 * jq); }
            __builtin_amdgcn_sched_barrier(0);
            _Pragma("unroll") for (int u = 0; u < 16; ++u) { pa += av_[u] * tv_[u].x; pb += av_[u] * tv_[u].y; }
            *(LAS f32x4*)(PTF + (2 * sq) * 64 + 4 * jq) = pa; *(LAS f32x4*)(PTF + (2 * sq + 1) * 64 + 4 * jq) = pb;
            *(LAS v2u*)(I_PT + (2 * sq) * 64 + 4 * jq) = (v2u){pk2(pa[0], pa[1]), pk2(pa[2], pa[3])}; *(LAS v2u*)(I_PT + (2 * sq + 1) * 64 + 4 * jq) = (v2u){pk2(pb[0], pb[1]), pk2(pb[2], pb[3])};
        } else if (tid >= 256 && tid < 320) {
            const int u = (tid - 256) >> 2, s4 = (tid & 3) * 4; f32x4 q = (f32x4){0.f, 0.f, 0.f, 0.f};
            float mk_[16]; f32x4 t4_[16];
            _Pragma("unroll") for (int x = 0; x < 16; ++x) { mk_[x] = M[(16 + u) * MS + x]; t4_[x] = *(const LAS f32x4*)(T + x * TS + s4); }
            __builtin_amdgcn_sched_barrier(0);
            _Pragma("unroll") for (int x = 0; x < 16; ++x) q += t4_[x] * mk_[x];
            _Pragma("unroll") for (int e = 0; e < 4; ++e) { QF[u * 17 + s4 + e] = q[e]; I_QT[(s4 + e) * 16 + u] = (bf16)f2bf(q[e]); }
        }
    });
    PP_BAR();
    PP_SLOTS({
        LAS float* RTF = (LAS float*)(L + P_RTF); LAS float* M = (LAS float*)(L + P_M); LAS float* PTF = (LAS float*)(L + P_PTF); LAS float* QF = (LAS float*)(L + P_QF);
        LAS bf16* I_PT = (LAS bf16*)(L + P_IMG + PI_PT); LAS bf16* I_QT = (LAS bf16*)(L + P_IMG + PI_QT);
        if (tid < 128) {
            const int sq = tid >> 4, jq = tid & 15; f32x4 pa = *(const LAS f32x4*)(RTF + (2 * sq) * 64 + 4 * jq), pb = *(const LAS f32x4*)(RTF + (2 * sq + 1) * 64 + 4 * jq);
            f32x2 mv_[16]; f32x4 pv_[16];
            _Pragma("unroll") for (int u = 0; u < 16; ++u) { mv_[u] = *(const LAS f32x2*)(M + u * MS + 16 + 2 * sq); pv_[u] = *(const LAS f32x4*)(PTF + u * 64 + 4 * jq); }
            __builtin_amdgcn_sched_barrier(0);
            _Pragma("unroll") for (int u = 0; u < 16; ++u) { pa += pv_[u] * mv_[u].x; pb += pv_[u] * mv_[u].y; }
            *(LAS v2u*)(I_PT + (16 + 2 * sq) * 64 + 4 * jq) = (v2u){pk2(pa[0], pa[1]), pk2(pa[2], pa[3])}; *(LAS v2u*)(I_PT + (17 + 2 * sq) * 64 + 4 * jq) = (v2u){pk2(pb[0], pb[1]), pk2(pb[2], pb[3])};
        } else if (tid >= 256 && tid < 320) {
            const int u = (tid - 256) >> 2, s4 = (tid & 3) * 4; f32x4 q = *(const LAS f32x4*)(M + (16 + u) * MS + 16 + s4);
            float qf_[16]; f32x4 m4_[16];
            _Pragma("unroll") for (int x = 0; x < 16; ++x) { qf_[x] = QF[u * 17 + x]; m4_[x] = *(const LAS f32x4*)(M + x * MS + 16 + s4); }
            __builtin_amdgcn_sched_barrier(0);
            _Pragma("unroll") for (int x = 0; x < 16; ++x) q += m4_[x] * qf_[x];
            _Pragma("unroll") for (int e = 0; e < 4; ++e) I_QT[(16 + s4 + e) * 16 + u] = (bf16)f2bf(q[e]);
        }
    });
    PP_BAR();
    PP_SLOTS({
        const int nl = n - nbase;
        unsigned char* dst = F.ws + WS_IMG + ((size_t)chain * NBLK_H1 + nl) * IMG_BYTES;
        for (int q = tid; q < IMG_BYTES / 16; q += NTHR) {
            int so;
            if (q < 256) so = PI_PT + q * 16; else if (q < 512) so = PI_BK + ((q - 256) >> 2) * (BKS * 2) + ((q - 256) & 3) * 16;
            else if (q < 640) so = PI_VT + (q - 512) * 16; else if (q < 704) so = PI_QT + (q - 640) * 16; else so = PI_W16 + (q - 704) * 16;
            const v2u lo = *(const LAS v2u*)(L + P_IMG + so), hh = *(const LAS v2u*)(L + P_IMG + so + 8);
            *(v4u*)(dst + q * 16) = (v4u){lo.x, lo.y, hh.x, hh.y}; }
    });
    asm volatile("s_waitcnt lgkmcnt(0)\n\ts_barrier" ::: "memory");
    }
#undef PP_LOAD
#undef PP_BAR
#undef PP_SLOTS
}

constexpr int SL_PT = 0, SL_BK = 4352, SL_VT = SL_BK + 5120, SL_QT = SL_VT + 3072, SL_W16 = SL_QT + 1536, SL_BUF = SL_W16 + 256;
constexpr int SL_YL = 3 * SL_BUF, SL_END = SL_YL + 2 * 4096;
static_assert((SL_BUF % 16) == 0 && SL_END <= 131072, "scan lds map");

__device__ __forceinline__ void rwkv_scan(Frame& F, CArgs& A, int chain, int nlo, int nhi) {
    const int b = chain >> 3, h = chain & 7;
    const int tid = F.tid, lane = F.lane, wave = F.wave;
    LAS unsigned char* L = F.lds;
    const unsigned char* img0 = F.ws + WS_IMG + (size_t)chain * NBLK_H1 * IMG_BYTES;
    const int cnt = nhi - nlo;
#define S3_BAR() asm volatile("s_waitcnt lgkmcnt(0)\n\ts_barrier" ::: "memory")
    if (wave >= 2) {
        bf16* Y1 = (bf16*)(F.ws + R_Y1);
        const int ht = tid - 128;
        int lsrc[2], ldst[2]; bool lok[2];
#pragma unroll
        for (int i = 0; i < 2; ++i) { const int q = ht + 384 * i; lok[i] = q < IMG_BYTES / 16; lsrc[i] = lok[i] ? q * 16 : 0; int d;
            if (q < 256) d = SL_PT + (q >> 3) * 136 + (q & 7) * 16;
            else if (q < 512) d = SL_BK + ((q - 256) >> 2) * 80 + ((q - 256) & 3) * 16;
            else if (q < 640) d = SL_VT + ((q - 512) >> 1) * 48 + ((q - 512) & 1) * 16;
            else if (q < 704) d = SL_QT + ((q - 640) >> 1) * 48 + ((q - 640) & 1) * 16;
            else d = SL_W16 + (q - 704) * 16;
            ldst[i] = d; }
        const bool pw = wave < 6; const int pt = 4 * ((wave - 2) & 3) + (lane >> 4), pc = 4 * (lane & 15);
        const f32x4 c_lg = *(const f32x4*)(A.in[22] + 64 * h + pc), c_lb = *(const f32x4*)(A.in[23] + 64 * h + pc);
        const bf16* Gp = (const bf16*)(F.ws + WS_G) + 64 * h + pc; const float* RKp = (const float*)(F.ws + WS_RK) + h;
#define S3_LOAD(m, pf) do { const int mm_ = (m) < cnt ? (m) : cnt - 1; const unsigned char* ip_ = img0 + (size_t)mm_ * IMG_BYTES; pf[0] = *(const v4u*)(ip_ + lsrc[0]); pf[1] = *(const v4u*)(ip_ + lsrc[1]); } while (0)
#define S3_LAND(buf, pf) do { *(LAS v4u*)(L + (buf) * SL_BUF + ldst[0]) = pf[0]; if (lok[1]) *(LAS v4u*)(L + (buf) * SL_BUF + ldst[1]) = pf[1]; } while (0)
#define S3_PLOAD(m, gg, xv, rk) do { const int mm_ = (m) < cnt ? (m) : cnt - 1; const int nn_ = nlo + mm_; const size_t r0_ = nn_ == 0 ? (size_t)MR : (size_t)(b * SEQ + 16 * (nn_ - 1)); \
        gg = *(const v2u*)(Gp + (r0_ + pt) * 512); rk = RKp[(r0_ + pt) * 8]; (void)xv; } while (0)
#define S3_HELP(m, pfN, ggC, xvC, rkC) do { \
        const int cb = (m) & 1; const int b3n = b3 == 2 ? 0 : b3 + 1; \
        if ((m) + 1 < cnt) S3_LAND(b3n, pfN); \
        S3_LOAD((m) + 5, pfN); \
        S3_BAR(); \
        if (pw) { const f32x4 y = *(const LAS f32x4*)(L + SL_YL + cb * 4096 + (pt * 64 + pc) * 4); \
          const int nn_ = nlo + (m); const int r0 = nn_ == 0 ? MR : b * SEQ + 16 * (nn_ - 1); \
          const float mean = sum16((y[0] + y[1]) + (y[2] + y[3])) * (1.0f / 64.0f); const f32x4 d = y - mean; \
          const float var = sum16((d[0] * d[0] + d[1] * d[1]) + (d[2] * d[2] + d[3] * d[3])) * (1.0f / 64.0f); const float rs = rsqrtf(var + 64e-5f); \
          const float g0 = bflo(ggC.x), g1 = bfhi(ggC.x), g2 = bflo(ggC.y), g3 = bfhi(ggC.y); \
          { const LAS bf16* vl_ = (const LAS bf16*)(L + b3 * SL_BUF + SL_VT) + pc * 24 + pt; xvC[0] = bf2f(vl_[0]); xvC[1] = bf2f(vl_[24]); xvC[2] = bf2f(vl_[48]); xvC[3] = bf2f(vl_[72]); } \
          const float o0 = (d[0] * rs * c_lg[0] + c_lb[0] + rkC * xvC[0]) * g0, o1 = (d[1] * rs * c_lg[1] + c_lb[1] + rkC * xvC[1]) * g1, \
                      o2 = (d[2] * rs * c_lg[2] + c_lb[2] + rkC * xvC[2]) * g2, o3 = (d[3] * rs * c_lg[3] + c_lb[3] + rkC * xvC[3]) * g3; \
          if (nn_ > 0 || b == 0) { v2u ov; ov.x = pk2(o0, o1); ov.y = pk2(o2, o3); *(v2u*)(Y1 + (size_t)(r0 + pt) * DM + 512 + 64 * h + pc) = ov; } } \
        S3_PLOAD((m) + 4, ggC, xvC, rkC); b3 = b3n; \
    } while (0)
        v4u pf0[2], pf1[2], pf2[2], pf3[2]; v2u gg0, gg1, gg2, gg3; float xv0[4], xv1[4], xv2[4], xv3[4], rk0, rk1, rk2, rk3;
        int b3 = 0;
        S3_LOAD(0, pf0); S3_LAND(0, pf0); S3_LOAD(1, pf1); S3_LOAD(2, pf2); S3_LOAD(3, pf3); S3_LOAD(4, pf0);
        S3_PLOAD(0, gg0, xv0, rk0); S3_PLOAD(1, gg1, xv1, rk1); S3_PLOAD(2, gg2, xv2, rk2); S3_PLOAD(3, gg3, xv3, rk3);
        S3_BAR();
        int m = 0;
#pragma unroll 1
        for (; m + 3 < cnt; m += 4) {
            S3_HELP(m, pf1, gg0, xv0, rk0);
            S3_HELP(m + 1, pf2, gg1, xv1, rk1);
            S3_HELP(m + 2, pf3, gg2, xv2, rk2);
            S3_HELP(m + 3, pf0, gg3, xv3, rk3);
        }
        if (m < cnt) { S3_HELP(m, pf1, gg0, xv0, rk0); ++m; }
        if (m < cnt) { S3_HELP(m, pf2, gg1, xv1, rk1); ++m; }
        if (m < cnt) { S3_HELP(m, pf3, gg2, xv2, rk2); ++m; }
#undef S3_LOAD
#undef S3_LAND
#undef S3_PLOAD
#undef S3_HELP
    } else {
        const int it = wave, qi = lane & 31, hi = lane >> 5;
        f32x16 z0 = (f32x16){0.f,0.f,0.f,0.f,0.f,0.f,0.f,0.f,0.f,0.f,0.f,0.f,0.f,0.f,0.f,0.f}, z1 = z0;
        float* zs = (float*)(F.ws + WS_ZS) + ((size_t)(chain * 2 + it) * 2 * 64 + lane) * 16;
        if (nlo > 0) { z0 = *(const f32x16*)zs; z1 = *(const f32x16*)(zs + 64 * 16); }
        S3_BAR();
        int b3 = 0;
#define S3_PK(dst, zz, o) do { dst.x = pg8::cvt_pk_bf16(zz[o + 0], zz[o + 1]); dst.y = pg8::cvt_pk_bf16(zz[o + 2], zz[o + 3]); dst.z = pg8::cvt_pk_bf16(zz[o + 4], zz[o + 5]); dst.w = pg8::cvt_pk_bf16(zz[o + 6], zz[o + 7]); } while (0)
#pragma unroll 1
        for (int m = 0; m < cnt; ++m) {
            const int cb = m & 1;
            const LAS unsigned char* B_ = L + b3 * SL_BUF; b3 = b3 == 2 ? 0 : b3 + 1;
            const bf16x8 vfr = *(const LAS bf16x8*)(B_ + SL_VT + (32 * it + qi) * 48 + hi * 16);
            const bf16x8 qf = *(const LAS bf16x8*)(B_ + SL_QT + qi * 48 + hi * 16);
            v4u aw[4];
#pragma unroll
            for (int ks = 0; ks < 4; ++ks) {
                const LAS unsigned char* pp = B_ + SL_PT + qi * 136 + (16 * ks + 4 * hi) * 2;
                const v2u lo = *(const LAS v2u*)pp, hh = *(const LAS v2u*)(pp + 16); aw[ks] = (v4u){lo.x, lo.y, hh.x, hh.y}; }
            v4u bw[2]; bf16x8 kf[2]; f32x4 wv[2][4];
            const LAS float* w16 = (const LAS float*)(B_ + SL_W16) + hi * 32;
#pragma unroll
            for (int jt = 0; jt < 2; ++jt) { const LAS unsigned char* bp = B_ + SL_BK + (32 * jt + qi) * 80;
                const v2u lo = *(const LAS v2u*)(bp + 8 * hi), hh = *(const LAS v2u*)(bp + 16 + 8 * hi); bw[jt] = (v4u){lo.x, lo.y, hh.x, hh.y};
                kf[jt] = *(const LAS bf16x8*)(bp + 32 + 16 * hi);
#pragma unroll
                for (int r4 = 0; r4 < 4; ++r4) wv[jt][r4] = *(const LAS f32x4*)(w16 + jt * 16 + 4 * r4); }
            __builtin_amdgcn_sched_barrier(0);
            v4u zb[4]; S3_PK(zb[0], z0, 0); S3_PK(zb[1], z0, 8); S3_PK(zb[2], z1, 0); S3_PK(zb[3], z1, 8);
            f32x16 acc = (f32x16){0.f,0.f,0.f,0.f,0.f,0.f,0.f,0.f,0.f,0.f,0.f,0.f,0.f,0.f,0.f,0.f};
            acc = __builtin_amdgcn_mfma_f32_32x32x16_bf16(qf, vfr, acc, 0, 0, 0);
#pragma unroll
            for (int ks = 0; ks < 4; ++ks) acc = __builtin_amdgcn_mfma_f32_32x32x16_bf16(__builtin_bit_cast(bf16x8, aw[ks]), __builtin_bit_cast(bf16x8, zb[ks]), acc, 0, 0, 0);
            f32x16 zn0, zn1;
#pragma unroll
            for (int r4 = 0; r4 < 4; ++r4)
#pragma unroll
                for (int e = 0; e < 4; ++e) { zn0[4 * r4 + e] = z0[4 * r4 + e] * wv[0][r4][e]; zn1[4 * r4 + e] = z1[4 * r4 + e] * wv[1][r4][e]; }
            { LAS float* YL = (LAS float*)(L + SL_YL + cb * 4096);
#pragma unroll
              for (int r = 8; r < 16; ++r) YL[(crow(r, hi) - 16) * 64 + 32 * it + qi] = acc[r]; }
            v4u sab; S3_PK(sab, acc, 0);
            zn0 = __builtin_amdgcn_mfma_f32_32x32x16_bf16(kf[0], vfr, zn0, 0, 0, 0);
            zn1 = __builtin_amdgcn_mfma_f32_32x32x16_bf16(kf[1], vfr, zn1, 0, 0, 0);
            zn0 = __builtin_amdgcn_mfma_f32_32x32x16_bf16(__builtin_bit_cast(bf16x8, bw[0]), __builtin_bit_cast(bf16x8, sab), zn0, 0, 0, 0);
            zn1 = __builtin_amdgcn_mfma_f32_32x32x16_bf16(__builtin_bit_cast(bf16x8, bw[1]), __builtin_bit_cast(bf16x8, sab), zn1, 0, 0, 0);
            z0 = zn0; z1 = zn1;
            S3_BAR();
        }
        if (nhi < NBLK) { *(f32x16*)zs = z0; *(f32x16*)(zs + 64 * 16) = z1; }
#undef S3_PK
    }
#undef S3_BAR
    __syncthreads();
}

__device__ __forceinline__ void final_phase(Frame& F, CArgs& A) {
    const float* part = (const float*)(F.ws + WS_PART); const float* gf = A.in[4]; float* out = F.out; const float* hin = (const float*)(F.ws + WS_HFIN);
    const int gw = F.wg * NWAVES + F.wave, NGW = F.G * NWAVES, lane = F.lane;
    f32x4 gv[4];
#pragma unroll
    for (int j = 0; j < 4; ++j) gv[j] = *(const f32x4*)(gf + j * 256 + lane * 4);
    for (int row = gw; row < MR; row += NGW) {
        const float rs = pg8::row_rstd(part, row);
#pragma unroll
        for (int j = 0; j < 4; ++j) { const size_t o = (size_t)row * DM + j * 256 + lane * 4; *(f32x4*)(out + o) = *(const f32x4*)(hin + o) * rs * gv[j]; }
    }
}

__device__ __forceinline__ void meta_res_gemm(Frame& F, const bf16* Aop, int lda, const bf16* Bop, int ldb, int K, float* hmeta, bf16* Abuf, float* part, int mode, int g) {
    const int lane = F.lane, wave = F.wave, nb = wave & 3, kh = wave >> 2, kq = 8 * (lane >> 4), r16 = lane & 15;
    const int khalf = K / 2, k0 = kh * khalf, nks = khalf / 32;
    const bf16* ap = Aop + (size_t)(MR + r16) * lda + k0 + kq;
    const bf16* bp = Bop + (size_t)(64 * g + 16 * nb + r16) * ldb + k0 + kq;
    pg8::f32x4 d = (pg8::f32x4){0.f, 0.f, 0.f, 0.f};
#pragma unroll 4
    for (int k = 0; k < nks; ++k) { const bf16x8 af = *(const bf16x8*)(ap + 32 * k); const bf16x8 bfv = *(const bf16x8*)(bp + 32 * k); d = __builtin_amdgcn_mfma_f32_16x16x32_bf16(af, bfv, d, 0, 0, 0); }
    LAS float* red = (LAS float*)F.lds;
    if (kh == 1) *(LAS pg8::f32x4*)(red + (nb * 64 + lane) * 4) = d;
    __syncthreads();
    if (kh == 0) {
        const pg8::f32x4 o = *(const LAS pg8::f32x4*)(red + (nb * 64 + lane) * 4); d += o;
        const int col = 64 * g + 16 * nb + r16;
#pragma unroll
        for (int r = 0; r < 4; ++r) { const int row = 4 * (lane >> 4) + r; float h = hmeta[(size_t)row * DM + col] + d[r]; hmeta[(size_t)row * DM + col] = h; d[r] = h;
            if (mode) Abuf[(size_t)(MR + row) * DM + col] = (bf16)f2bf(h); }
    }
    __syncthreads();
    if (mode) {
        if (kh == 0) {
#pragma unroll
            for (int r = 0; r < 4; ++r) { const float ss = sum16(d[r] * d[r]); if (r16 == 0) red[(4 * (lane >> 4) + r) * 4 + nb] = ss; }
        }
        __syncthreads();
        if (F.tid < 16) { const pg8::f32x4 v = *(const LAS pg8::f32x4*)(red + F.tid * 4); part[(size_t)(MR + F.tid) * 16 + g] = (v[0] + v[1]) + (v[2] + v[3]); }
        __syncthreads();
    }
}

#ifdef NO_ATTN
#define ATTN_UNIT(b, k, q) do { } while (0)
#else
#define ATTN_UNIT(b, k, q) attn_unit(F, A.in[12], (b), (k), (q))
#endif
constexpr int N_PHASES = 17;
#ifndef RES_SP2
#define RES_SP2 true
#endif
#ifndef DBGLAST
#define DBGLAST 6
#endif
#ifndef DBG15
#define DBG15 3
#endif
#ifndef DBG_NPH
#define DBG_NPH 18
#endif
__global__ void __launch_bounds__(NTHR, 2) hyb_fwd(Args args) {
    extern __shared__ __attribute__((aligned(16))) unsigned char lds[];
    const int lo = args.ph_lo, hi = args.ph_hi;
#if MK_N_LAUNCHES == 1
    {
        for (int u = threadIdx.x; u < (LDS_BYTES - LDSCTL_OFF) / 4; u += NTHR) ((LAS unsigned*)((LAS unsigned char*)lds + LDSCTL_OFF))[u] = 0u;
        __syncthreads();
        if (threadIdx.x == 0) (void)xb_add(&((unsigned*)(args.ws + WS_CTL))[1024 + XB_XCNT(xb_xcc_id())], 1u);
    }
#endif
    const int wave_s = __builtin_amdgcn_readfirstlane(threadIdx.x >> 6);
#ifndef PROBE_MASK
#define PROBE_MASK 0u
#endif
#pragma unroll 1
    for (int pq = 2 * lo; pq < 2 * hi; ++pq) {
        const int p = pq >> 1; if ((pq & 1) && !((PROBE_MASK >> p) & 1u)) continue;
#define PHF() CArgs* ap_ = (CArgs*)__builtin_amdgcn_kernarg_segment_ptr(); asm volatile("" : "+s"(ap_)); CArgs& A = *ap_; \
        unsigned z_; asm volatile("s_mov_b32 %0, 0" : "=s"(z_)); \
        Frame F; F.tid = (wave_s << 6) | (int)__builtin_amdgcn_mbcnt_hi(~0u, __builtin_amdgcn_mbcnt_lo(~0u, z_)); asm volatile("" : "+v"(F.tid)); \
        F.lds = (LAS unsigned char*)lds; F.lane = F.tid & 63; F.wave = __builtin_amdgcn_readfirstlane(F.tid >> 6); F.G = gridDim.x; F.wg = blockIdx.x; F.out = A.out; F.ws = A.ws; \
        unsigned char* ws = A.ws; float* part = (float*)(ws + WS_PART); float* hmeta = (float*)(ws + WS_HMETA); pg8::bf16_t* Abuf = (pg8::bf16_t*)(ws + WS_A); (void)part; (void)hmeta; (void)Abuf
        int kind, layer = 0, ch = 0, sub = 2;
        switch (p) {
            case 0: kind = 0; break; case 1: kind = 1; break; case 2: kind = 2; break; case 3: kind = 3; sub = 0; break;
            case 4: kind = 4; break; case 5: kind = 5; break; case 6: kind = 3; break;
            case 7: kind = 6; break; case 8: kind = 7; break; case 9: kind = 9; break; case 10: kind = 7; ch = 1; break; case 11: kind = 9; ch = 1; break;
            case 12: kind = 3; sub = 1; break;
            case 13: kind = 4; layer = 1; break; case 14: kind = 5; layer = 1; break; case 15: kind = 3; layer = 1; break;
            default: kind = 8; break;
        }
        if (kind == 0) { PHF(); p0_prologue(F, A); }
        else if (kind == 1) { PHF(); pg8::Gemm g{Abuf, (const pg8::bf16_t*)(ws + W_IN0), MP, NIN, DM, DM, DM}; pg8::StaticOrder S; S.init(MP, NIN, F.G, F.wg);
            pg8::EpiIn0 E{(pg8::bf16_t*)(ws + R_U), (pg8::bf16_t*)(ws + R_WC), (pg8::bf16_t*)(ws + R_GB), part};
            pg8::gemm_phase<pg8::EpiIn0, pg8::StaticOrder, true, true, DM, DM, DM>(F.lds, g, S, E, F.tid); }
        else if (kind == 2) { PHF(); conv0_phase(F, A); }
        else if (kind == 3) { PHF();
            const bool o0 = (sub == 0), o1 = (sub == 1), od = (sub == 2);
            const pg8::bf16_t* Aop = (const pg8::bf16_t*)(ws + (o0 ? R_Y0 : o1 ? R_Y1 : R_HM));
            const pg8::bf16_t* Bop = (const pg8::bf16_t*)(ws + (o0 ? W_OUT0 : o1 ? W_OUT1 : (layer ? W_DN1 : W_DN0)));
            const int Kd = od ? DFF : DM, ldbd = od ? DFF : DM;
            const float* base = o0 ? A.in[0] : (const float*)A.out;
            const pg8::Gemm g{Aop, Bop, MP, DM, Kd, Kd, ldbd};
            pg8::StaticOrder S; S.init(MR, DM, F.G, F.wg);
            const bool lastres = od && layer == 1;
            pg8::EpiRes E{base, lastres ? (float*)(ws + WS_HFIN) : (float*)A.out, hmeta, Abuf, part, 1, o0 ? 1 : 0, lastres ? 1 : 0};
            if (od) pg8::gemm_phase<pg8::EpiRes, pg8::StaticOrder, true, RES_SP2, DFF, DFF, DFF>(F.lds, g, S, E, F.tid);
            else pg8::gemm_phase<pg8::EpiRes, pg8::StaticOrder, true, RES_SP2, DM, DM, DM>(F.lds, g, S, E, F.tid);
            if (blockIdx.x < 16 && !(pq & 1)) {
                CArgs* am_ = (CArgs*)__builtin_amdgcn_kernarg_segment_ptr(); asm volatile("" : "+s"(am_)); unsigned char* wsm = am_->ws;
                unsigned zm_; asm volatile("s_mov_b32 %0, 0" : "=s"(zm_));
                Frame Fm; Fm.tid = (wave_s << 6) | (int)__builtin_amdgcn_mbcnt_hi(~0u, __builtin_amdgcn_mbcnt_lo(~0u, zm_)); asm volatile("" : "+v"(Fm.tid));
                Fm.lds = (LAS unsigned char*)lds; Fm.lane = Fm.tid & 63; Fm.wave = __builtin_amdgcn_readfirstlane(Fm.tid >> 6); Fm.G = gridDim.x; Fm.wg = blockIdx.x; Fm.out = nullptr; Fm.ws = wsm;
                const bf16* Am = (const bf16*)(wsm + (o0 ? R_Y0 : o1 ? R_Y1 : R_HM));
                const bf16* Bm = (const bf16*)(wsm + (o0 ? W_OUT0 : o1 ? W_OUT1 : (layer ? W_DN1 : W_DN0)));
                meta_res_gemm(Fm, Am, od ? DFF : DM, Bm, od ? DFF : DM, od ? DFF : DM, (float*)(wsm + WS_HMETA), (bf16*)(wsm + WS_A), (float*)(wsm + WS_PART), 1, (int)blockIdx.x);
            } }
        else if (kind == 4) { PHF(); pg8::Gemm g{Abuf, (const pg8::bf16_t*)(ws + (layer ? W_UP1 : W_UP0)), MP, 2 * DFF, DM, DM, DM}; pg8::StaticOrder S; S.init(MP, 2 * DFF, F.G, F.wg);
            pg8::EpiUpConv E{ws, A.in[26] + (size_t)layer * 3 * DFF, A.in[27] + (size_t)layer * DFF};
            pg8::gemm_phase<pg8::EpiUpConv, pg8::StaticOrder, true, true, DM, DM, DM>(F.lds, g, S, E, F.tid); }
        else if (kind == 5) { PHF(); ffn_fix_phase(F, A, layer); }
        else if (kind == 6) { PHF(); pg8::Gemm g{Abuf, (const pg8::bf16_t*)(ws + W_IN1), MP, NIN, DM, DM, DM}; pg8::StaticOrder S; S.init(MP, NIN, F.G, F.wg);
            pg8::EpiIn1 E{(pg8::bf16_t*)(ws + R_Q), (pg8::bf16_t*)(ws + R_KB), (pg8::bf16_t*)(ws + R_VB), (pg8::bf16_t*)(ws + R_PR), part, (const float*)(ws + WS_ROPE), (const float*)(ws + WS_ROPE) + TT * 32};
            pg8::gemm_phase<pg8::EpiIn1, pg8::StaticOrder, true, true, DM, DM, DM>(F.lds, g, S, E, F.tid); }
        else if (kind == 7) { PHF();
            const int cnt = ch == 0 ? NBLK_H1 : NBLK - NBLK_H1, nbase = ch == 0 ? 0 : NBLK_H1;
            rwkv_prep_phase(F, A, nbase, cnt);
        }
        else if (kind == 9) { PHF();
            const int NCH = 64;
            if (F.G > NCH && F.wg < NCH) rwkv_scan(F, A, F.wg, ch == 0 ? 0 : NBLK_H1, ch == 0 ? NBLK_H1 : NBLK);
            else {
                if (F.G <= NCH) for (int c = F.wg; c < NCH; c += F.G) rwkv_scan(F, A, c, ch == 0 ? 0 : NBLK_H1, ch == 0 ? NBLK_H1 : NBLK);
                if (ch == 0) { const int NAW = F.G > NCH ? F.G - NCH : F.G, aw = F.G > NCH ? F.wg - NCH : F.wg;
                    for (int id = aw; id < 514; id += NAW) { if (id < 512) ATTN_UNIT(id >> 6, (id >> 5) & 1, id & 31); else ATTN_UNIT(0, id - 512, -1); } }
            }
        }
        else if (kind == 8) { PHF(); final_phase(F, A); }
#if MK_N_LAUNCHES == 1
        if (pq + 1 < 2 * hi) {
            if (hi > 1000) cg::this_grid().sync();
            CArgs* ab_ = (CArgs*)__builtin_amdgcn_kernarg_segment_ptr(); asm volatile("" : "+s"(ab_));
            unsigned zb_; asm volatile("s_mov_b32 %0, 0" : "=s"(zb_));
            const bool t0 = (wave_s == 0) && (__builtin_amdgcn_mbcnt_hi(~0u, __builtin_amdgcn_mbcnt_lo(~0u, zb_)) == 0u);
            xcd_barrier((unsigned*)(ab_->ws + WS_CTL) + 1024, (volatile LAS unsigned*)((LAS unsigned char*)lds + MISC_OFF) + 8, t0);
#ifdef BAR_PROBE
            if (p == 5) { for (int rep_ = 0; rep_ < BAR_PROBE; ++rep_) xcd_barrier((unsigned*)(ab_->ws + WS_CTL) + 1024, (volatile LAS unsigned*)((LAS unsigned char*)lds + MISC_OFF) + 8, t0); }
#endif
        }
#endif
    }
}

extern "C" void kernel_launch(void* const* d_in, const int* in_sizes, int n_in, void* d_out, int out_size, void* d_ws, size_t ws_size, hipStream_t stream) {
    static int grid = 0;
    if (grid == 0) {
        if (n_in != 29 || out_size != MR * DM || ws_size < WS_END) { fprintf(stderr, "kernel_launch: unexpected shapes (n_in %d out %d ws %zu)\n", n_in, out_size, ws_size); grid = -1; return; }
        int dev = 0, cus = 0, per_cu = 0;
        if (hipGetDevice(&dev) != hipSuccess || hipDeviceGetAttribute(&cus, hipDeviceAttributeMultiprocessorCount, dev) != hipSuccess) { grid = -1; return; }
        if (hipFuncSetAttribute((const void*)hyb_fwd, hipFuncAttributeMaxDynamicSharedMemorySize, LDS_BYTES) != hipSuccess) { fprintf(stderr, "kernel_launch: hipFuncSetAttribute failed\n"); grid = -1; return; }
        if (hipOccupancyMaxActiveBlocksPerMultiprocessor(&per_cu, (const void*)hyb_fwd, NTHR, LDS_BYTES) != hipSuccess || per_cu < 1) { fprintf(stderr, "kernel_launch: occupancy query says %d\n", per_cu); per_cu = 1; }
        (void)hipGetLastError();
        grid = cus;
    }
    if (grid < 0) return;
    Args a{};
    for (int i = 0; i < 29; ++i) a.in[i] = (const float*)d_in[i];
    a.out = (float*)d_out; a.ws = (unsigned char*)d_ws;
#if MK_N_LAUNCHES == 1
    if (hipMemsetAsync((char*)d_ws + WS_CTL, 0, 65536, stream) != hipSuccess) { fprintf(stderr, "kernel_launch: memset failed\n"); return; }
    a.ph_lo = 0; a.ph_hi = N_PHASES;
    void* kargs[] = {&a};
    hipError_t e = hipLaunchCooperativeKernel((const void*)hyb_fwd, dim3(grid), dim3(NTHR), kargs, LDS_BYTES, stream);
    if (e != hipSuccess) fprintf(stderr, "cooperative launch failed: %s (grid %d)\n", hipGetErrorString(e), grid);
#else
    for (int p = 0; p < N_PHASES; ++p) { a.ph_lo = p; a.ph_hi = p + 1; hipLaunchKernelGGL(hyb_fwd, dim3(grid), dim3(NTHR), LDS_BYTES, stream, a); }
#endif
}
```

Before: 1.438 ms.

## Precompute row rstd into LDS per tile; batch row loads in prologue and final

GEMM phases with RMS-norm epilogues now compute each tile's 256 row reciprocal-std values once, into a double-buffered LDS slot while the previous tile runs, instead of every lane re-reading 16 partial sums per row. The prologue and final-norm loops issue loads for four rows before using them, to increase memory-level parallelism. The weight transpose loads all 32 values before scaling, and the meta GEMM k-loop unroll goes from 4 to 11. The LDS buffer at a fixed offset could collide with other LDS use, and the per-row loads across the tile add some overhead.

```diff
diff --git a/kernel.hip b/kernel.hip
--- a/kernel.hip
+++ b/kernel.hip
@@ -40,8 +40,13 @@
         const int nig = WGM * nN, gid = wgid / nig, fm = gid * WGM, gsz = (nM - fm) < WGM ? (nM - fm) : WGM;
         u.pm = fm + ((wgid % nig) % gsz); u.pn = (wgid % nig) / gsz; return true;
     }
-    __device__ __forceinline__ void a_ready(const Unit&) const {}
+    __device__ __forceinline__ void a_ready(const Unit&, int, int) const {}
     __device__ __forceinline__ void done(const Unit&) const {}
+};
+#define PG8_RSL ((PG8_LAS float*)(131072 + 4096))
+struct RsOrder : StaticOrder {
+    const float* part;
+    __device__ __forceinline__ void a_ready(const Unit& u, int ui, int tid) const;
 };
 
 __device__ __forceinline__ unsigned cvt_pk_bf16(float lo, float hi) { unsigned r; asm volatile("v_cvt_pk_bf16_f32 %0, %1, %2" : "=v"(r) : "v"(lo), "v"(hi)); return r; }
@@ -53,18 +58,19 @@
     const float s = ((a[0] + a[1]) + (a[2] + a[3])) + ((b[0] + b[1]) + (b[2] + b[3])) + ((c[0] + c[1]) + (c[2] + c[3])) + ((d[0] + d[1]) + (d[2] + d[3]));
     return rsqrtf(s * (1.0f / 1024.0f) + 1e-6f);
 }
+__device__ __forceinline__ void RsOrder::a_ready(const Unit& u, int ui, int tid) const { if (tid < 256) PG8_RSL[(ui & 1) * 256 + tid] = row_rstd(part, u.pm * BM + tid); }
 __device__ __forceinline__ int tpos_of_row(int row) { return row < MR ? (NMETA + (row & (SEQ - 1))) : (row < MR + NMETA ? row - MR : 0); }
 
 struct EpiIn0 {
     static constexpr bool PERM = true, AFTER_DRAIN = false;
     bf16_t* U; bf16_t* WC; bf16_t* GB; const float* part;
-    __device__ __forceinline__ void operator()(const f32x4 (&acc)[2][2][4][2], const Unit& u, int wr, int wc, int fr, int fq) const {
+    __device__ __forceinline__ void operator()(const f32x4 (&acc)[2][2][4][2], const Unit& u, int wr, int wc, int fr, int fq, int ui) const {
         const int row0 = u.pm * BM + wr * 64 + fr;
 #pragma unroll
         for (int ai = 0; ai < 2; ++ai)
 #pragma unroll
             for (int m = 0; m < 4; ++m) {
-                const int row = row0 + ai * HALF + m * 16; const float rs = row_rstd(part, row);
+                const int row = row0 + ai * HALF + m * 16; const float rs = PG8_RSL[(ui & 1) * 256 + (row - u.pm * BM)];
                 if (u.pn < 8) {
                     bf16_t* dst = (u.pn < 4 ? U : WC) + (size_t)row * 512 + (u.pn & 3) * 128 + wc * 32 + 8 * fq;
                     const f32x4 a0 = acc[ai][0][m][0] * rs, a1 = acc[ai][0][m][1] * rs, b0 = acc[ai][1][m][0] * rs, b1 = acc[ai][1][m][1] * rs;
@@ -82,7 +88,7 @@
 struct EpiRes {
     static constexpr bool PERM = true, AFTER_DRAIN = false;
     const float* base; float* out; float* hmeta; bf16_t* Abuf; float* part; int mode; int in_nat, out_nat;
-    __device__ __forceinline__ void operator()(const f32x4 (&acc)[2][2][4][2], const Unit& u, int wr, int wc, int fr, int fq) const {
+    __device__ __forceinline__ void operator()(const f32x4 (&acc)[2][2][4][2], const Unit& u, int wr, int wc, int fr, int fq, int ui) const {
         const size_t tb = (size_t)(u.pm * 4 + u.pn) * 65536; const int wl = ((wr * 4 + wc) * 64 + fq * 16 + fr) * 8;
 #pragma unroll
         for (int ai = 0; ai < 2; ++ai)
@@ -110,15 +116,15 @@
 struct EpiUpConv {
     static constexpr bool PERM = true, AFTER_DRAIN = false;
     unsigned char* ws; const float* cw; const float* cb;
-    __device__ __forceinline__ void operator()(const f32x4 (&acc)[2][2][4][2], const Unit& u, int wr, int wc, int fr, int fq) const {
+    __device__ __forceinline__ void operator()(const f32x4 (&acc)[2][2][4][2], const Unit& u, int wr, int wc, int fr, int fq, int ui) const {
         bf16_t* HM = (bf16_t*)(ws + EO_HM); float* EDGE_G = (float*)(ws + EO_EDGE_G); float* EDGE_V = (float*)(ws + EO_EDGE_V); float* HALO = (float*)(ws + EO_HALO); const float* part = (const float*)(ws + EO_PART);
         const int c0 = u.pn * 128 + wc * 32 + 8 * fq, row0 = u.pm * BM + wr * 64 + fr;
         PG8_LAS f32x4* X = (PG8_LAS f32x4*)131072;
         if (fr >= 14) {
 #pragma unroll
-            for (int ai = 0; ai < 2; ++ai) { const float rs = row_rstd(part, row0 + ai * HALF + 48); const int sidx = ((((2 * ai + wr) * 2 + (fr - 14)) * 4 + wc) * 4 + fq) * 2; X[sidx] = acc[ai][0][3][0] * rs; X[sidx + 1] = acc[ai][0][3][1] * rs;
+            for (int ai = 0; ai < 2; ++ai) { const float rs = PG8_RSL[(ui & 1) * 256 + (row0 - u.pm * BM) + ai * HALF + 48]; const int sidx = ((((2 * ai + wr) * 2 + (fr - 14)) * 4 + wc) * 4 + fq) * 2; X[sidx] = acc[ai][0][3][0] * rs; X[sidx + 1] = acc[ai][0][3][1] * rs;
                 if (ai == 1 && u.pm < 64 && wr == 1) { float* hp = HALO + ((size_t)(u.pm * 2 + (fr - 14))) * 2816 + c0; *(f32x4*)hp = acc[1][0][3][0] * rs; *(f32x4*)(hp + 4) = acc[1][0][3][1] * rs; } }
-            if (u.pm == 64 && wr == 0) { const float rs = row_rstd(part, row0); float* hp = HALO + ((size_t)(64 * 2 + (fr - 14))) * 2816 + c0; *(f32x4*)hp = acc[0][0][0][0] * rs; *(f32x4*)(hp + 4) = acc[0][0][0][1] * rs; }
+            if (u.pm == 64 && wr == 0) { const float rs = PG8_RSL[(ui & 1) * 256 + (row0 - u.pm * BM)]; float* hp = HALO + ((size_t)(64 * 2 + (fr - 14))) * 2816 + c0; *(f32x4*)hp = acc[0][0][0][0] * rs; *(f32x4*)(hp + 4) = acc[0][0][0][1] * rs; }
         }
         asm volatile("s_waitcnt lgkmcnt(0)\n\ts_barrier" ::: "memory");
         const f32x4 w0a = *(const f32x4*)(cw + c0), w0b = *(const f32x4*)(cw + c0 + 4), w1a = *(const f32x4*)(cw + 2816 + c0), w1b = *(const f32x4*)(cw + 2816 + c0 + 4),
@@ -131,7 +137,7 @@
             f32x4 q1a = x15a, q1b = x15b, q2a = x14a, q2b = x14b;
 #pragma unroll
             for (int m = 0; m < 4; ++m) {
-                const int row = row0 + ai * HALF + m * 16; const float rs = row_rstd(part, row);
+                const int row = row0 + ai * HALF + m * 16; const float rs = PG8_RSL[(ui & 1) * 256 + (row - u.pm * BM)];
                 const f32x4 ga = acc[ai][0][m][0] * rs, gb = acc[ai][0][m][1] * rs;
                 const f32x4 r1a = ror1_4(ga), r1b = ror1_4(gb), r2a = ror2_4(ga), r2b = ror2_4(gb);
                 f32x4 p1a = r1a, p1b = r1b, p2a = r2a, p2b = r2b;
@@ -154,13 +160,13 @@
 struct EpiIn1 {
     static constexpr bool PERM = true, AFTER_DRAIN = false;
     bf16_t* Q; bf16_t* KB; bf16_t* VB; bf16_t* PR; const float* part; const float* ropec; const float* ropes;
-    __device__ __forceinline__ void operator()(const f32x4 (&acc)[2][2][4][2], const Unit& u, int wr, int wc, int fr, int fq) const {
+    __device__ __forceinline__ void operator()(const f32x4 (&acc)[2][2][4][2], const Unit& u, int wr, int wc, int fr, int fq, int ui) const {
         const int row0 = u.pm * BM + wr * 64 + fr;
 #pragma unroll
         for (int ai = 0; ai < 2; ++ai)
 #pragma unroll
             for (int m = 0; m < 4; ++m) {
-                const int row = row0 + ai * HALF + m * 16; const float rs = row_rstd(part, row);
+                const int row = row0 + ai * HALF + m * 16; const float rs = PG8_RSL[(ui & 1) * 256 + (row - u.pm * BM)];
                 if (u.pn >= 3) {
 #pragma unroll
                     for (int bj = 0; bj < 2; ++bj) *(u32x4*)(PR + (size_t)row * PRW + (u.pn - 3) * 256 + bj * HALF + wc * 32 + 8 * fq) = pack8(acc[ai][bj][m][0] * rs, acc[ai][bj][m][1] * rs);
@@ -221,7 +227,7 @@
                 for (int n = 0; n < 2; ++n) acc[a][b][m][n] = (f32x4){0.f, 0.f, 0.f, 0.f};
     bf16x8 At[4][2], B0[2][2], B1[2][2];
     const char* cA = (const char*)g.A + (size_t)cur.pm * tstepA; const char* cB = (const char*)g.Bt + (size_t)cur.pn * tstepB;
-    S.a_ready(cur);
+    S.a_ready(cur, 0, tid);
     if constexpr (SP2) {
         PG8_STAGE(PG8_SB(0, 0), cB, voffB); PG8_STAGE(PG8_SB(0, 1), cB + hstepB, voffB); PG8_STAGE(PG8_SA(0, 0), cA, voffA); PG8_STAGE(PG8_SA(0, 1), cA + hstepA, voffA);
         if (wr == 1) PG8_BAR;
@@ -243,7 +249,7 @@
             const char* a1 = cA + (size_t)(t + 1) * kstep;
             const char* a2 = last ? nA : cA + (size_t)(t + 2) * kstep; const char* b2 = last ? nB : cB + (size_t)(t + 2) * kstep;
             const char* a3 = a2 + kstep; const char* b3 = b2 + kstep;
-            if (last && has_next) S.a_ready(nxt);
+            if (last && has_next) S.a_ready(nxt, ui + 1, tid);
             if constexpr (SP2) {
             PG8_LDB(B0, 0, 0); PG8_LDB(B1, 0, 1); PG8_SCHED; PG8_LDA(At, 0, 0); PG8_STAGE(PG8_SA(1, 1), a1 + hstepA, voffA);
             PG8_WAIT_V(8); PG8_WAIT_L(0); PG8_BAR; PG8_MMA(0, 0, At, B0); PG8_MMA(0, 1, At, B1); PG8_BAR; PG8_SCHED;
@@ -273,7 +279,7 @@
             }
         }
         if constexpr (ALIGN_EPI) { if (wr == 0) PG8_BAR; }
-        if constexpr (!Epi::AFTER_DRAIN) { E(acc, cur, wr, wc, fr, fq); S.done(cur); }
+        if constexpr (!Epi::AFTER_DRAIN) { E(acc, cur, wr, wc, fr, fq, ui); S.done(cur); }
         if (!has_next) break;
 #pragma unroll
         for (int a = 0; a < 2; ++a)
@@ -460,8 +466,14 @@
 }
 __device__ __forceinline__ void p0_transpose_item(const float* W, int K, int N, bf16* WT, const float* gvec, int kind, LAS float* scr, int item, int nblk, int lane) {
     const int kb = item / nblk, db = item % nblk, k0 = 64 * kb, d0 = 32 * db, n0 = colmap(kind, d0);
-#pragma unroll 8
-    for (int i = 0; i < 32; ++i) { const int kk = 2 * i + (lane >> 5); float v = W[(size_t)(k0 + kk) * N + n0 + (lane & 31)]; if (gvec) v *= gvec[k0 + kk]; scr[kk * 33 + (lane & 31)] = v; }
+    float wv_[32];
+#pragma unroll
+    for (int i = 0; i < 32; ++i) { const int kk = 2 * i + (lane >> 5); wv_[i] = W[(size_t)(k0 + kk) * N + n0 + (lane & 31)]; }
+    if (gvec) {
+#pragma unroll
+        for (int i = 0; i < 32; ++i) wv_[i] *= gvec[k0 + 2 * i + (lane >> 5)]; }
+#pragma unroll
+    for (int i = 0; i < 32; ++i) scr[(2 * i + (lane >> 5)) * 33 + (lane & 31)] = wv_[i];
     LDS_WAIT(); asm volatile("" ::: "memory");
     const int c = lane & 7;
 #pragma unroll
@@ -495,15 +507,29 @@
     p0_job(F, scr, gw, NGW, base, A.in[18], 128, 512, WS_LORA + 2 * 512 * 64 * 2, nullptr, 0);
     const float* x = A.in[0]; const float* meta = A.in[1];
     bf16* A0 = (bf16*)(ws + WS_A); float* part = (float*)(ws + WS_PART); float* hmeta = (float*)(ws + WS_HMETA);
-    for (int row = gw; row < MP; row += NGW) {
+    for (int row = gw; row < MR; row += 4 * NGW) {
+        f32x4 v[4][4];
+#pragma unroll
+        for (int r = 0; r < 4; ++r) { const int rr = row + r * NGW < MR ? row + r * NGW : row;
+#pragma unroll
+            for (int j = 0; j < 4; ++j) v[r][j] = *(const GAS f32x4*)(x + (size_t)rr * DM + j * 256 + lane * 4); }
+#pragma unroll
+        for (int r = 0; r < 4; ++r) { const int rr = row + r * NGW; if (rr < MR) { float ss = 0.f;
+#pragma unroll
+            for (int j = 0; j < 4; ++j) { const f32x4 w = v[r][j]; ss += (w[0] * w[0] + w[1] * w[1]) + (w[2] * w[2] + w[3] * w[3]);
+                v2u o; o.x = pk2(w[0], w[1]); o.y = pk2(w[2], w[3]); *(GAS v2u*)(A0 + (size_t)rr * DM + j * 256 + lane * 4) = o; }
+            ss = wave_sum(ss);
+            if (lane < 16) part[(size_t)rr * 16 + lane] = lane == 0 ? ss : 0.f; } }
+    }
+    for (int row = MR + gw; row < MP; row += NGW) {
         float* pp = part + (size_t)row * 16;
         if (row < MR + NMETA) {
-            const float* src = row < MR ? x + (size_t)row * DM : meta + (size_t)(row - MR) * DM;
+            const float* src = meta + (size_t)(row - MR) * DM;
             float ss = 0.f;
 #pragma unroll
             for (int j = 0; j < 4; ++j) { const f32x4 v = *(const GAS f32x4*)(src + j * 256 + lane * 4); ss += (v[0] * v[0] + v[1] * v[1]) + (v[2] * v[2] + v[3] * v[3]);
                 v2u o; o.x = pk2(v[0], v[1]); o.y = pk2(v[2], v[3]); *(GAS v2u*)(A0 + (size_t)row * DM + j * 256 + lane * 4) = o;
-                if (row >= MR) *(GAS f32x4*)(hmeta + (size_t)(row - MR) * DM + j * 256 + lane * 4) = v; }
+                *(GAS f32x4*)(hmeta + (size_t)(row - MR) * DM + j * 256 + lane * 4) = v; }
             ss = wave_sum(ss);
             if (lane < 16) pp[lane] = lane == 0 ? ss : 0.f;
         } else {
@@ -1046,10 +1072,16 @@
     f32x4 gv[4];
 #pragma unroll
     for (int j = 0; j < 4; ++j) gv[j] = *(const f32x4*)(gf + j * 256 + lane * 4);
-    for (int row = gw; row < MR; row += NGW) {
-        const float rs = pg8::row_rstd(part, row);
-#pragma unroll
-        for (int j = 0; j < 4; ++j) { const size_t o = (size_t)row * DM + j * 256 + lane * 4; *(f32x4*)(out + o) = *(const f32x4*)(hin + o) * rs * gv[j]; }
+    for (int row = gw; row < MR; row += 4 * NGW) {
+        f32x4 hv[4][4]; float rs[4];
+#pragma unroll
+        for (int r = 0; r < 4; ++r) { const int rr = row + r * NGW < MR ? row + r * NGW : row; rs[r] = pg8::row_rstd(part, rr);
+#pragma unroll
+            for (int j = 0; j < 4; ++j) hv[r][j] = *(const f32x4*)(hin + (size_t)rr * DM + j * 256 + lane * 4); }
+#pragma unroll
+        for (int r = 0; r < 4; ++r) { const int rr = row + r * NGW; if (rr < MR) {
+#pragma unroll
+            for (int j = 0; j < 4; ++j) *(f32x4*)(out + (size_t)rr * DM + j * 256 + lane * 4) = hv[r][j] * rs[r] * gv[j]; } }
     }
 }
 
@@ -1059,7 +1091,7 @@
     const bf16* ap = Aop + (size_t)(MR + r16) * lda + k0 + kq;
     const bf16* bp = Bop + (size_t)(64 * g + 16 * nb + r16) * ldb + k0 + kq;
     pg8::f32x4 d = (pg8::f32x4){0.f, 0.f, 0.f, 0.f};
-#pragma unroll 4
+#pragma unroll 11
     for (int k = 0; k < nks; ++k) { const bf16x8 af = *(const bf16x8*)(ap + 32 * k); const bf16x8 bfv = *(const bf16x8*)(bp + 32 * k); d = __builtin_amdgcn_mfma_f32_16x16x32_bf16(af, bfv, d, 0, 0, 0); }
     LAS float* red = (LAS float*)F.lds;
     if (kh == 1) *(LAS pg8::f32x4*)(red + (nb * 64 + lane) * 4) = d;
@@ -1133,9 +1165,9 @@
             default: kind = 8; break;
         }
         if (kind == 0) { PHF(); p0_prologue(F, A); }
-        else if (kind == 1) { PHF(); pg8::Gemm g{Abuf, (const pg8::bf16_t*)(ws + W_IN0), MP, NIN, DM, DM, DM}; pg8::StaticOrder S; S.init(MP, NIN, F.G, F.wg);
+        else if (kind == 1) { PHF(); pg8::Gemm g{Abuf, (const pg8::bf16_t*)(ws + W_IN0), MP, NIN, DM, DM, DM}; pg8::RsOrder S; S.init(MP, NIN, F.G, F.wg); S.part = part;
             pg8::EpiIn0 E{(pg8::bf16_t*)(ws + R_U), (pg8::bf16_t*)(ws + R_WC), (pg8::bf16_t*)(ws + R_GB), part};
-            pg8::gemm_phase<pg8::EpiIn0, pg8::StaticOrder, true, true, DM, DM, DM>(F.lds, g, S, E, F.tid); }
+            pg8::gemm_phase<pg8::EpiIn0, pg8::RsOrder, true, true, DM, DM, DM>(F.lds, g, S, E, F.tid); }
         else if (kind == 2) { PHF(); conv0_phase(F, A); }
         else if (kind == 3) { PHF();
             const bool o0 = (sub == 0), o1 = (sub == 1), od = (sub == 2);
@@ -1158,13 +1190,13 @@
                 const bf16* Bm = (const bf16*)(wsm + (o0 ? W_OUT0 : o1 ? W_OUT1 : (layer ? W_DN1 : W_DN0)));
                 meta_res_gemm(Fm, Am, od ? DFF : DM, Bm, od ? DFF : DM, od ? DFF : DM, (float*)(wsm + WS_HMETA), (bf16*)(wsm + WS_A), (float*)(wsm + WS_PART), 1, (int)blockIdx.x);
             } }
-        else if (kind == 4) { PHF(); pg8::Gemm g{Abuf, (const pg8::bf16_t*)(ws + (layer ? W_UP1 : W_UP0)), MP, 2 * DFF, DM, DM, DM}; pg8::StaticOrder S; S.init(MP, 2 * DFF, F.G, F.wg);
+        else if (kind == 4) { PHF(); pg8::Gemm g{Abuf, (const pg8::bf16_t*)(ws + (layer ? W_UP1 : W_UP0)), MP, 2 * DFF, DM, DM, DM}; pg8::RsOrder S; S.init(MP, 2 * DFF, F.G, F.wg); S.part = part;
             pg8::EpiUpConv E{ws, A.in[26] + (size_t)layer * 3 * DFF, A.in[27] + (size_t)layer * DFF};
-            pg8::gemm_phase<pg8::EpiUpConv, pg8::StaticOrder, true, true, DM, DM, DM>(F.lds, g, S, E, F.tid); }
+            pg8::gemm_phase<pg8::EpiUpConv, pg8::RsOrder, true, true, DM, DM, DM>(F.lds, g, S, E, F.tid); }
         else if (kind == 5) { PHF(); ffn_fix_phase(F, A, layer); }
-        else if (kind == 6) { PHF(); pg8::Gemm g{Abuf, (const pg8::bf16_t*)(ws + W_IN1), MP, NIN, DM, DM, DM}; pg8::StaticOrder S; S.init(MP, NIN, F.G, F.wg);
+        else if (kind == 6) { PHF(); pg8::Gemm g{Abuf, (const pg8::bf16_t*)(ws + W_IN1), MP, NIN, DM, DM, DM}; pg8::RsOrder S; S.init(MP, NIN, F.G, F.wg); S.part = part;
             pg8::EpiIn1 E{(pg8::bf16_t*)(ws + R_Q), (pg8::bf16_t*)(ws + R_KB), (pg8::bf16_t*)(ws + R_VB), (pg8::bf16_t*)(ws + R_PR), part, (const float*)(ws + WS_ROPE), (const float*)(ws + WS_ROPE) + TT * 32};
-            pg8::gemm_phase<pg8::EpiIn1, pg8::StaticOrder, true, true, DM, DM, DM>(F.lds, g, S, E, F.tid); }
+            pg8::gemm_phase<pg8::EpiIn1, pg8::RsOrder, true, true, DM, DM, DM>(F.lds, g, S, E, F.tid); }
         else if (kind == 7) { PHF();
             const int cnt = ch == 0 ? NBLK_H1 : NBLK - NBLK_H1, nbase = ch == 0 ? 0 : NBLK_H1;
             rwkv_prep_phase(F, A, nbase, cnt);
```

Result: faster. 1.334 ms (-7.2%).
